# Kernel tuning notes

Hardware: AMD Instinct MI355X
Metric: run time of the kernel (lower is better)

## Reference

```python
"""One inference step of a 2-layer hybrid decoder trunk for a prompt group and a sample group sharing the same weights.

Layer (post-norm, DeepNorm residual scaling, adaLN conditioning):
  u  = x*(1+scale1(c)) + shift1(c)
  [mLSTM heads | dilated-window attention heads] = split(u @ w_in)   (one combined input projection)
  x  = LayerNorm(ALPHA*x + (1+gate1(c)) * (concat(head groups) @ w_out))
  u2 = x*(1+scale2(c)) + shift2(c)
  x  = LayerNorm(ALPHA*x + (1+gate2(c)) * ConvFFN(u2))
ConvFFN: (silu(causal_dwconv3(u2 @ W_g)) * (u2 @ W_v)) @ W_down.

Inputs:
  x_prompt (BATCH, SEQ, D_MODEL), x_sample (DEC_BATCH, DEC_SEQ, D_MODEL)
  cache_k_win, cache_v_win (DEPTH, DEC_BATCH, min(MAX_WINDOW, PAST_LEN), H_A, HEAD_DIM)  rotated keys / values of the last positions
  state_C (DEPTH, DEC_BATCH, H_M, DK_M, DV_M)  stabilised mLSTM matrix memory (stored key-major, C^T)
  state_n (DEPTH, DEC_BATCH, H_M, DK_M), state_m (DEPTH, DEC_BATCH, H_M)
  state_conv (DEPTH, DEC_BATCH, CONV_W-1, D_FF)  last up-projected gate rows of the ConvFFN
  c_prompt (BATCH, D_MODEL), c_sample (DEC_BATCH, D_MODEL), then weights stacked over DEPTH.
Returns tuple:
  y_prompt (BATCH, SEQ, D_MODEL), y_sample (DEC_BATCH, DEC_SEQ, D_MODEL),
  k_win_prompt, v_win_prompt (DEPTH, BATCH, min(MAX_WINDOW, SEQ), H_A, HEAD_DIM),
  C_prompt (DEPTH, BATCH, H_M, DK_M, DV_M), n_prompt (DEPTH, BATCH, H_M, DK_M), m_prompt (DEPTH, BATCH, H_M),
  conv_prompt (DEPTH, BATCH, CONV_W-1, D_FF),
  k_win_sample, v_win_sample (DEPTH, DEC_BATCH, DEC_SEQ, H_A, HEAD_DIM)  (new rows),
  C_sample, n_sample, m_sample (updated states, leading DEC_BATCH), conv_sample (DEPTH, DEC_BATCH, CONV_W-1, D_FF).
"""
import functools
import jax
import jax.numpy as jnp
from jax import lax

D_MODEL = 2048
BATCH = 1
SEQ = 8192
DEPTH = 2
DEC_BATCH = 32
DEC_SEQ = 8
PAST_LEN = 8192

HEAD_DIM = 128
N_HEADS_TOTAL = D_MODEL // HEAD_DIM
H_M = N_HEADS_TOTAL // 2
H_A = N_HEADS_TOTAL - H_M
DK_M = HEAD_DIM // 2
DV_M = HEAD_DIM
MLSTM_CHUNK = 64
DILATIONS = ((128, 1), (512, 4), (2048, 16))
MAX_WINDOW = 2048
ATT_BLOCK = 128
ROPE_THETA = 10000.0
D_FF = 5632
CONV_W = 3
ALPHA = (2 * DEPTH) ** 0.25
BETA = (8 * DEPTH) ** -0.25
LN_EPS = 1e-5
HEAD_NORM_EPS = 1e-6
IN_SIZES = (H_M * DK_M, H_M * DK_M, H_M * DV_M, H_M * DV_M, H_M, H_M,
            H_A * HEAD_DIM, H_A * HEAD_DIM, H_A * HEAD_DIM)
D_IN = sum(IN_SIZES)


def _layer_norm(x, g, b):
    xf = x.astype(jnp.float32)
    mu = jnp.mean(xf, -1, keepdims=True)
    var = jnp.mean(jnp.square(xf - mu), -1, keepdims=True)
    y = (xf - mu) * lax.rsqrt(var + LN_EPS) * g.astype(jnp.float32) + b.astype(jnp.float32)
    return y.astype(x.dtype)


def _rope(x, pos):
    half = HEAD_DIM // 2
    inv = ROPE_THETA ** (-jnp.arange(half, dtype=jnp.float32) / half)
    ang = pos.astype(jnp.float32)[:, None] * inv[None, :]
    cos = jnp.cos(ang)[None, :, None, :]
    sin = jnp.sin(ang)[None, :, None, :]
    xf = x.astype(jnp.float32)
    x1, x2 = xf[..., :half], xf[..., half:]
    return jnp.concatenate([x1 * cos - x2 * sin, x2 * cos + x1 * sin], -1).astype(x.dtype)


def _split_cols(p):
    outs, start = [], 0
    for n in IN_SIZES:
        outs.append(p[..., start:start + n])
        start += n
    return outs


def _project_in(u, w_in, b_gate, pos):
    B, T, _ = u.shape
    f32 = jnp.float32
    qm, km, vm, om, ig, fg, qa, ka, va = _split_cols(u @ w_in)
    qm = qm.reshape(B, T, H_M, DK_M).astype(f32)
    km = km.reshape(B, T, H_M, DK_M).astype(f32) * (DK_M ** -0.5)
    vm = vm.reshape(B, T, H_M, DV_M).astype(f32)
    ig = ig.astype(f32) + b_gate[0].astype(f32)
    lf = jax.nn.log_sigmoid(fg.astype(f32) + b_gate[1].astype(f32))
    qa = _rope(qa.reshape(B, T, H_A, HEAD_DIM), pos)
    ka = _rope(ka.reshape(B, T, H_A, HEAD_DIM), pos)
    va = va.reshape(B, T, H_A, HEAD_DIM)
    return qm, km, vm, om, ig, lf, qa, ka, va


def _mlstm_chunk(carry, inp):
    C0, n0, m0 = carry
    q, k, v, ig, lf = inp
    L = q.shape[1]
    b = jnp.cumsum(lf, axis=1)
    causal = jnp.arange(L)[:, None] >= jnp.arange(L)[None, :]
    dmat = b[:, :, None] - b[:, None] + ig[:, None]
    dmat = jnp.where(causal[None, :, :, None], dmat, -jnp.inf)
    m_inter = b + m0[:, None]
    m = jnp.maximum(m_inter, dmat.max(axis=2))
    w = jnp.exp(dmat - m[:, :, None])
    g = jnp.exp(m_inter - m)
    s = jnp.einsum('bthk,bshk->btsh', q, k) * w
    num = g[..., None] * jnp.einsum('bthk,bhkv->bthv', q, C0) + jnp.einsum('btsh,bshv->bthv', s, v)
    den = g * jnp.einsum('bthk,bhk->bth', q, n0) + s.sum(2)
    h = num / jnp.maximum(jnp.abs(den), jnp.exp(-m))[..., None]
    a = b[:, -1:] - b + ig
    m_end = jnp.maximum(b[:, -1] + m0, a.max(1))
    ws = jnp.exp(a - m_end[:, None])
    g_end = jnp.exp(b[:, -1] + m0 - m_end)
    C1 = g_end[..., None, None] * C0 + jnp.einsum('bsh,bshk,bshv->bhkv', ws, k, v)
    n1 = g_end[..., None] * n0 + jnp.einsum('bsh,bshk->bhk', ws, k)
    return (C1, n1, m_end), h


def _mlstm_prompt(q, k, v, ig, lf):
    B, S = q.shape[:2]
    L = MLSTM_CHUNK
    NC = S // L

    def chunks(x):
        return jnp.moveaxis(x.reshape((B, NC, L) + x.shape[2:]), 1, 0)

    f32 = jnp.float32
    init = (jnp.zeros((B, H_M, DK_M, DV_M), f32), jnp.zeros((B, H_M, DK_M), f32), jnp.zeros((B, H_M), f32))
    state, h = lax.scan(_mlstm_chunk, init, (chunks(q), chunks(k), chunks(v), chunks(ig), chunks(lf)))
    h = jnp.moveaxis(h, 0, 1).reshape(B, S, H_M, DV_M)
    return h, state


def _dilated_branch_prompt(q, k, v, window, dil):
    B, S, H, D = q.shape
    U = S // dil
    nb = -(-U // ATT_BLOCK)
    Up = nb * ATT_BLOCK

    def sub(x):
        return jnp.transpose(x.reshape(B, U, dil, H, D), (0, 2, 1, 3, 4))

    qs = jnp.pad(sub(q), ((0, 0), (0, 0), (0, Up - U), (0, 0), (0, 0))).reshape(B, dil, nb, ATT_BLOCK, H, D)

    def kwin(x):
        xp = jnp.pad(sub(x), ((0, 0), (0, 0), (ATT_BLOCK, Up - U), (0, 0), (0, 0)))
        xp = xp.reshape(B, dil, nb + 1, ATT_BLOCK, H, D)
        return jnp.concatenate([xp[:, :, :-1], xp[:, :, 1:]], axis=3)

    ks, vs = kwin(k), kwin(v)
    s = jnp.einsum('bgnqhd,bgnkhd->bgnhqk', qs, ks)
    qi = jnp.arange(ATT_BLOCK)[:, None]
    ki = jnp.arange(2 * ATT_BLOCK)[None, :]
    dist = qi + ATT_BLOCK - ki
    key_sub = jnp.arange(nb)[:, None, None] * ATT_BLOCK - ATT_BLOCK + ki[None]
    valid = (dist >= 0) & (dist <= window // dil) & (key_sub >= 0)
    s = jnp.where(valid[:, None], s, -jnp.inf)
    m = s.max(-1)
    p = jnp.exp(s - m[..., None])
    den = p.sum(-1)
    num = jnp.einsum('bgnhqk,bgnkhd->bgnqhd', p, vs)

    def unsub(y):
        y = y.reshape((B, dil, Up) + y.shape[4:])[:, :, :U]
        y = jnp.moveaxis(y, 1, 2)
        return y.reshape((B, S) + y.shape[3:])

    return unsub(num), unsub(jnp.swapaxes(m, -1, -2)), unsub(jnp.swapaxes(den, -1, -2))


def _dilated_branch_sample(q, k_all, v_all, window, dil):
    T = q.shape[1]
    n_buf = k_all.shape[1] - T
    J = window // dil + 1
    idx = n_buf + jnp.arange(T)[:, None] - dil * jnp.arange(J)[None, :]
    valid = idx >= 0
    idxc = jnp.maximum(idx, 0)
    kg = k_all[:, idxc]
    vg = v_all[:, idxc]
    s = jnp.einsum('bthd,btjhd->bthj', q, kg)
    s = jnp.where(valid[None, :, None, :], s, -jnp.inf)
    m = s.max(-1)
    p = jnp.exp(s - m[..., None])
    den = p.sum(-1)
    num = jnp.einsum('bthj,btjhd->bthd', p, vg)
    return num, m, den


def _combine(parts):
    M = parts[0][1]
    for _, m, _ in parts[1:]:
        M = jnp.maximum(M, m)
    num, m0, den0 = parts[0]
    w0 = jnp.exp(m0 - M)
    acc_num = w0[..., None] * num
    acc_den = w0 * den0
    for num, m, den in parts[1:]:
        w = jnp.exp(m - M)
        acc_num = acc_num + w[..., None] * num
        acc_den = acc_den + w * den
    return acc_num / acc_den[..., None]


def _mixer_merge(h, om, g_head, att, w_out):
    B, T = h.shape[:2]
    hn = h * lax.rsqrt(jnp.mean(h * h, -1, keepdims=True) + HEAD_NORM_EPS) * g_head.astype(jnp.float32)
    hm = hn.reshape(B, T, H_M * DV_M) * jax.nn.sigmoid(om.astype(jnp.float32))
    cat = jnp.concatenate([hm, att.reshape(B, T, H_A * HEAD_DIM)], -1).astype(w_out.dtype)
    return cat @ w_out


def _conv_ffn(u, buf, w_up, conv_w, conv_b, w_down):
    T = u.shape[1]
    gv = u @ w_up
    g, v = gv[..., :D_FF], gv[..., D_FF:]
    gp = jnp.concatenate([buf.astype(g.dtype), g], axis=1)
    acc = gp[:, 0:T] * conv_w[0]
    for j in range(1, CONV_W):
        acc = acc + gp[:, j:j + T] * conv_w[j]
    a = jax.nn.silu(acc + conv_b) * v
    return a @ w_down, gp[:, T:]


def _prompt_core(qm, km, vm, ig, lf, qa, ka, va):
    S = qm.shape[1]
    h, (C, n, m) = _mlstm_prompt(qm, km, vm, ig, lf)
    q = qa.astype(jnp.float32) * (HEAD_DIM ** -0.5)
    k = ka.astype(jnp.float32)
    v = va.astype(jnp.float32)
    att = _combine([_dilated_branch_prompt(q, k, v, w, d) for (w, d) in DILATIONS])
    wp = min(MAX_WINDOW, S)
    return h, att, (ka[:, S - wp:], va[:, S - wp:], C, n, m)


def _sample_core(qm, km, vm, ig, lf, qa, ka, va, cache_k, cache_v, C0, n0, m0):
    f32 = jnp.float32
    (C, n, m), h = _mlstm_chunk((C0.astype(f32), n0.astype(f32), m0.astype(f32)), (qm, km, vm, ig, lf))
    q = qa.astype(f32) * (HEAD_DIM ** -0.5)
    k_all = jnp.concatenate([cache_k.astype(f32), ka.astype(f32)], axis=1)
    v_all = jnp.concatenate([cache_v.astype(f32), va.astype(f32)], axis=1)
    att = _combine([_dilated_branch_sample(q, k_all, v_all, w, d) for (w, d) in DILATIONS])
    return h, att, (ka, va, C, n, m)


def _trunk_layer(x, c, pos, core, conv_buf, w_ada, b_ada, w_in, b_gate, g_head, w_out,
                 ln1_g, ln1_b, w_up, conv_w, conv_b, w_down, ln2_g, ln2_b):
    mod = (jax.nn.silu(c) @ w_ada + b_ada)[:, None, :]
    sh1, sc1, gt1, sh2, sc2, gt2 = jnp.split(mod, 6, axis=-1)
    u = x * (1 + sc1) + sh1
    qm, km, vm, om, ig, lf, qa, ka, va = _project_in(u, w_in, b_gate, pos)
    h, att, mix_state = core(qm, km, vm, ig, lf, qa, ka, va)
    mix = _mixer_merge(h, om, g_head, att, w_out)
    x = _layer_norm(ALPHA * x + (1 + gt1) * mix, ln1_g, ln1_b)
    u2 = x * (1 + sc2) + sh2
    f, new_buf = _conv_ffn(u2, conv_buf, w_up, conv_w, conv_b, w_down)
    x = _layer_norm(ALPHA * x + (1 + gt2) * f, ln2_g, ln2_b)
    return x, mix_state, new_buf


def setup_inputs(seed: int = 0) -> dict:
    key = jax.random.key(seed)
    ks = jax.random.split(key, 32)
    f32 = jnp.float32

    def nrm(k, shape, s):
        return s * jax.random.normal(k, shape, f32)

    wb = min(MAX_WINDOW, PAST_LEN)
    b_gate = jnp.stack([nrm(ks[0], (DEPTH, H_M), 0.1),
                        jnp.linspace(3.0, 6.0, H_M, dtype=f32)[None, :] + nrm(ks[1], (DEPTH, H_M), 0.1)], axis=1)
    return {
        'x_prompt': nrm(ks[2], (BATCH, SEQ, D_MODEL), 1.0),
        'x_sample': nrm(ks[3], (DEC_BATCH, DEC_SEQ, D_MODEL), 1.0),
        'cache_k_win': nrm(ks[4], (DEPTH, DEC_BATCH, wb, H_A, HEAD_DIM), 1.0),
        'cache_v_win': nrm(ks[5], (DEPTH, DEC_BATCH, wb, H_A, HEAD_DIM), 1.0),
        'state_C': nrm(ks[6], (DEPTH, DEC_BATCH, H_M, DK_M, DV_M), 1.0),
        'state_n': nrm(ks[7], (DEPTH, DEC_BATCH, H_M, DK_M), 1.0),
        'state_m': nrm(ks[8], (DEPTH, DEC_BATCH, H_M), 1.0),
        'state_conv': nrm(ks[9], (DEPTH, DEC_BATCH, CONV_W - 1, D_FF), 1.0),
        'c_prompt': nrm(ks[10], (BATCH, D_MODEL), 1.0),
        'c_sample': nrm(ks[11], (DEC_BATCH, D_MODEL), 1.0),
        'w_ada': nrm(ks[12], (DEPTH, D_MODEL, 6 * D_MODEL), 0.1 * D_MODEL ** -0.5),
        'b_ada': nrm(ks[13], (DEPTH, 6 * D_MODEL), 0.02),
        'w_in': nrm(ks[14], (DEPTH, D_MODEL, D_IN), D_MODEL ** -0.5),
        'b_gate': b_gate,
        'g_head': 1.0 + nrm(ks[15], (DEPTH, H_M, DV_M), 0.02),
        'w_out': nrm(ks[16], (DEPTH, D_MODEL, D_MODEL), BETA * D_MODEL ** -0.5),
        'ln1_g': 1.0 + nrm(ks[17], (DEPTH, D_MODEL), 0.02),
        'ln1_b': nrm(ks[18], (DEPTH, D_MODEL), 0.02),
        'w_up': nrm(ks[19], (DEPTH, D_MODEL, 2 * D_FF), D_MODEL ** -0.5),
        'conv_w': nrm(ks[20], (DEPTH, CONV_W, D_FF), CONV_W ** -0.5),
        'conv_b': nrm(ks[21], (DEPTH, D_FF), 0.02),
        'w_down': nrm(ks[22], (DEPTH, D_FF, D_MODEL), BETA * (2.0 / (D_FF + D_MODEL)) ** 0.5),
        'ln2_g': 1.0 + nrm(ks[23], (DEPTH, D_MODEL), 0.02),
        'ln2_b': nrm(ks[24], (DEPTH, D_MODEL), 0.02),
    }


def reference(x_prompt, x_sample, cache_k_win, cache_v_win, state_C, state_n, state_m, state_conv,
              c_prompt, c_sample, w_ada, b_ada, w_in, b_gate, g_head, w_out, ln1_g, ln1_b,
              w_up, conv_w, conv_b, w_down, ln2_g, ln2_b):
    B, S = x_prompt.shape[:2]
    T = x_sample.shape[1]
    pos_p = jnp.arange(S, dtype=jnp.int32)
    pos_s = PAST_LEN + jnp.arange(T, dtype=jnp.int32)
    xp, xs = x_prompt, x_sample
    kp_l, vp_l, Cp_l, np_l, mp_l, bp_l = [], [], [], [], [], []
    ks_l, vs_l, Cs_l, ns_l, ms_l, bs_l = [], [], [], [], [], []
    for l in range(DEPTH):
        wl = (w_ada[l], b_ada[l], w_in[l], b_gate[l], g_head[l], w_out[l], ln1_g[l], ln1_b[l],
              w_up[l], conv_w[l], conv_b[l], w_down[l], ln2_g[l], ln2_b[l])
        buf0 = jnp.zeros((B, CONV_W - 1, D_FF), xp.dtype)
        xp, (kp, vp, Cp, n_p, mp), bp = _trunk_layer(xp, c_prompt, pos_p, _prompt_core, buf0, *wl)
        core_s = functools.partial(_sample_core, cache_k=cache_k_win[l], cache_v=cache_v_win[l],
                                   C0=state_C[l], n0=state_n[l], m0=state_m[l])
        xs, (ksn, vsn, Cs, n_s, ms), bs = _trunk_layer(xs, c_sample, pos_s, core_s, state_conv[l], *wl)
        kp_l.append(kp); vp_l.append(vp); Cp_l.append(Cp); np_l.append(n_p); mp_l.append(mp); bp_l.append(bp)
        ks_l.append(ksn); vs_l.append(vsn); Cs_l.append(Cs); ns_l.append(n_s); ms_l.append(ms); bs_l.append(bs)
    return (xp, xs,
            jnp.stack(kp_l), jnp.stack(vp_l), jnp.stack(Cp_l), jnp.stack(np_l), jnp.stack(mp_l), jnp.stack(bp_l),
            jnp.stack(ks_l), jnp.stack(vs_l), jnp.stack(Cs_l), jnp.stack(ns_l), jnp.stack(ms_l), jnp.stack(bs_l))
```

## Files before the change

kernel.hip:

```cpp
#include <hip/hip_runtime.h>
#include <cstdio>
#include <cstdint>
namespace pg8 {
#define PG8_LAS __attribute__((address_space(3)))
typedef unsigned short bf16_t;
typedef short bf16x8 __attribute__((ext_vector_type(8)));
typedef float f32x4 __attribute__((ext_vector_type(4)));
typedef unsigned u32x4 __attribute__((ext_vector_type(4)));
constexpr int BM = 256, BK = 64, HALF = 128, HTB = HALF * BK * 2  , STAGE_BYTES = 8 * HTB, NXCD = 8, WGM = 8;

__host__ __device__ __forceinline__ int lds_byte(int r, int c) { const int st = (r >> 4) * 2 + (c >> 5), rr = r & 15, cc = c & 31, ob = rr * 64 + cc * 2; return st * 1024 + (ob ^ (((ob >> 9) & 1) << 5)); }
__host__ __device__ __forceinline__ void stage_rc(int b, int& R, int& C) { const int st = b / 1024, sb = b % 1024, swz = sb ^ (((sb >> 9) & 1) << 5); R = (st >> 1) * 16 + swz / 64; C = (st & 1) * 32 + (swz % 64) / 2; }
__host__ __device__ __forceinline__ int perm32(int rho) { const int n = rho >> 4, i = rho & 15; return 8 * (i >> 2) + 4 * n + (i & 3); }

struct Unit { int pm, pn, ks; };
struct Gemm { const bf16_t* A; const bf16_t* Bt; int M, N, K, ld; };

struct StaticOrder {
    int nM, nN, nwg, G, c;
    __host__ __device__ void init(int M, int N, int G_, int c_) { nM = M / BM; nN = N / BM; nwg = nM * nN; G = G_; c = c_; }
    __host__ __device__ bool next(int i, Unit& u) const {
        const long L = (long)i * G + c; if (L >= nwg) return false;
        int wgid = (int)L; { const int q = nwg / NXCD, r = nwg % NXCD, xcd = wgid % NXCD, off = wgid / NXCD; wgid = (xcd < r ? xcd * (q + 1) : r * (q + 1) + (xcd - r) * q) + off; }
        const int nig = WGM * nN, gid = wgid / nig, fm = gid * WGM, gsz = (nM - fm) < WGM ? (nM - fm) : WGM;
        u.pm = fm + ((wgid % nig) % gsz); u.pn = (wgid % nig) / gsz; u.ks = 0; return true;
    }
    __device__ __forceinline__ void a_ready(const Unit&) const {}
    __device__ __forceinline__ void done(const Unit&) const {}
};

__device__ __forceinline__ unsigned cvt_pk_bf16(float lo, float hi) { unsigned r; asm volatile("v_cvt_pk_bf16_f32 %0, %1, %2" : "=v"(r) : "v"(lo), "v"(hi)); return r; }
template <class Epi, class Sched, bool ALIGN_EPI = false, bool SP2 = false>
__device__ __forceinline__ void gemm_phase(PG8_LAS unsigned char* lds, const Gemm g, const Sched& S, const Epi& E) {
    int tid_ = threadIdx.x; asm volatile("" : "+v"(tid_));
    const int tid = tid_, wid = __builtin_amdgcn_readfirstlane(tid >> 6), lane = tid & 63, wr = wid >> 2, wc = wid & 3, fr = lane & 15, fq = lane >> 4;
    const int K = g.K, nt = K / BK;
    unsigned voffA[2], voffB[2];
#pragma unroll
    for (int i = 0; i < 2; ++i) { int R, C; stage_rc(tid * 16 + i * 8192, R, C); const int Rb = Epi::PERM ? ((R & ~31) + perm32(R & 31)) : R;
        voffA[i] = (unsigned)(R * g.ld + C) * 2u; voffB[i] = (unsigned)(Rb * g.ld + C) * 2u; }
    const size_t kstep = (size_t)(BK * 2);
    const size_t hstep = (size_t)HALF * g.ld * 2;
    const size_t tstep = 2 * hstep;
    const unsigned ldsw = (unsigned)wid * 1024u;
    const int aoff = lds_byte(wr * 64 + fr, fq * 8), boff = lds_byte(wc * 32 + fr, fq * 8);
#define PG8_SA(b, h) (((b) * 2 + (h)) * HTB)
#define PG8_SB(b, h) ((4 + (b) * 2 + (h)) * HTB)
#define PG8_STAGE(bufoff, gbase, voff) do { _Pragma("unroll") for (int _i = 0; _i < 2; ++_i) \
        __builtin_amdgcn_global_load_lds((const unsigned*)((const char*)(gbase) + (voff)[_i]), (PG8_LAS unsigned*)(lds + (bufoff) + ldsw + _i * 8192), 16, 0, 0); } while (0)
#define PG8_LDA(dst, b, h) do { _Pragma("unroll") for (int m = 0; m < 4; ++m) _Pragma("unroll") for (int k = 0; k < 2; ++k) dst[m][k] = *(const PG8_LAS bf16x8*)(lds + PG8_SA(b, h) + aoff + m * 2048 + k * 1024); } while (0)
#define PG8_LDB(dst, b, h) do { _Pragma("unroll") for (int n = 0; n < 2; ++n) _Pragma("unroll") for (int k = 0; k < 2; ++k) dst[n][k] = *(const PG8_LAS bf16x8*)(lds + PG8_SB(b, h) + boff + n * 2048 + k * 1024); } while (0)
#define PG8_MMA(ai, bj, At, Bt) do { __builtin_amdgcn_s_setprio(1); _Pragma("unroll") for (int m = 0; m < 4; ++m) _Pragma("unroll") for (int n = 0; n < 2; ++n) _Pragma("unroll") for (int k = 0; k < 2; ++k) \
        acc[ai][bj][m][n] = __builtin_amdgcn_mfma_f32_16x16x32_bf16(Bt[n][k], At[m][k], acc[ai][bj][m][n], 0, 0, 0); __builtin_amdgcn_s_setprio(0); } while (0)
#define PG8_WAIT_V(n) asm volatile("s_waitcnt vmcnt(" #n ")" ::: "memory")
#define PG8_WAIT_L(n) asm volatile("s_waitcnt lgkmcnt(" #n ")" ::: "memory")
#define PG8_BAR __builtin_amdgcn_s_barrier()
#define PG8_SCHED __builtin_amdgcn_sched_barrier(0)
    Unit cur, nxt; int ui = 0;
    if (!S.next(0, cur)) return;
    f32x4 acc[2][2][4][2];
#pragma unroll
    for (int a = 0; a < 2; ++a)
#pragma unroll
        for (int b = 0; b < 2; ++b)
#pragma unroll
            for (int m = 0; m < 4; ++m)
#pragma unroll
                for (int n = 0; n < 2; ++n) acc[a][b][m][n] = (f32x4){0.f, 0.f, 0.f, 0.f};
    bf16x8 At[4][2], B0[2][2], B1[2][2];
    const char* cA = (const char*)g.A + (size_t)cur.pm * tstep + (size_t)cur.ks * K * 2; const char* cB = (const char*)g.Bt + (size_t)cur.pn * tstep + (size_t)cur.ks * K * 2;
    S.a_ready(cur);
    if constexpr (SP2) {
        PG8_STAGE(PG8_SB(0, 0), cB, voffB); PG8_STAGE(PG8_SB(0, 1), cB + hstep, voffB); PG8_STAGE(PG8_SA(0, 0), cA, voffA); PG8_STAGE(PG8_SA(0, 1), cA + hstep, voffA);
        if (wr == 1) PG8_BAR;
        PG8_WAIT_V(2); PG8_BAR;
        PG8_STAGE(PG8_SB(1, 0), cB + kstep, voffB); PG8_STAGE(PG8_SA(1, 0), cA + kstep, voffA); PG8_STAGE(PG8_SB(1, 1), cB + hstep + kstep, voffB);
        PG8_WAIT_V(6); PG8_BAR;
    } else {
        PG8_STAGE(PG8_SB(0, 0), cB, voffB); PG8_STAGE(PG8_SA(0, 0), cA, voffA); PG8_STAGE(PG8_SB(0, 1), cB + hstep, voffB); PG8_STAGE(PG8_SA(0, 1), cA + hstep, voffA);
        if (wr == 1) PG8_BAR;
        PG8_WAIT_V(4); PG8_BAR;
        PG8_STAGE(PG8_SB(1, 0), cB + kstep, voffB); PG8_STAGE(PG8_SA(1, 0), cA + kstep, voffA); PG8_STAGE(PG8_SB(1, 1), cB + hstep + kstep, voffB);
        PG8_WAIT_V(6); PG8_BAR;
    }
    for (;;) {
        const bool has_next = S.next(ui + 1, nxt);
        const char* nA = has_next ? (const char*)g.A + (size_t)nxt.pm * tstep + (size_t)nxt.ks * K * 2 : cA; const char* nB = has_next ? (const char*)g.Bt + (size_t)nxt.pn * tstep + (size_t)nxt.ks * K * 2 : cB;
        for (int t = 0; t < nt; t += 2) {
            const bool last = (t == nt - 2);
            const char* a1 = cA + (size_t)(t + 1) * kstep;
            const char* a2 = last ? nA : cA + (size_t)(t + 2) * kstep; const char* b2 = last ? nB : cB + (size_t)(t + 2) * kstep;
            const char* a3 = a2 + kstep; const char* b3 = b2 + kstep;
            if (last && has_next) S.a_ready(nxt);
            if constexpr (SP2) {
            PG8_LDB(B0, 0, 0); PG8_LDB(B1, 0, 1); PG8_SCHED; PG8_LDA(At, 0, 0); PG8_STAGE(PG8_SA(1, 1), a1 + hstep, voffA);
            PG8_WAIT_V(8); PG8_WAIT_L(0); PG8_BAR; PG8_MMA(0, 0, At, B0); PG8_MMA(0, 1, At, B1); PG8_BAR; PG8_SCHED;
            PG8_LDA(At, 0, 1); PG8_STAGE(PG8_SB(0, 0), b2, voffB); PG8_STAGE(PG8_SB(0, 1), b2 + hstep, voffB); PG8_STAGE(PG8_SA(0, 0), a2, voffA);
            PG8_WAIT_V(8); PG8_WAIT_L(0); PG8_BAR; PG8_MMA(1, 0, At, B0); PG8_MMA(1, 1, At, B1); PG8_BAR; PG8_SCHED;
            PG8_LDB(B0, 1, 0); PG8_LDB(B1, 1, 1); PG8_SCHED; PG8_LDA(At, 1, 0); PG8_STAGE(PG8_SA(0, 1), a2 + hstep, voffA);
            PG8_WAIT_V(8); PG8_WAIT_L(0); PG8_BAR; PG8_MMA(0, 0, At, B0); PG8_MMA(0, 1, At, B1); PG8_BAR; PG8_SCHED;
            PG8_LDA(At, 1, 1); PG8_STAGE(PG8_SB(1, 0), b3, voffB); PG8_STAGE(PG8_SB(1, 1), b3 + hstep, voffB); PG8_STAGE(PG8_SA(1, 0), a3, voffA);
            PG8_WAIT_V(8); PG8_WAIT_L(0); PG8_BAR; PG8_MMA(1, 0, At, B0); PG8_MMA(1, 1, At, B1); PG8_BAR; PG8_SCHED;
            } else {
            PG8_LDB(B0, 0, 0); PG8_SCHED; PG8_LDA(At, 0, 0); PG8_STAGE(PG8_SA(1, 1), a1 + hstep, voffA);
            PG8_WAIT_L(8); PG8_BAR; PG8_WAIT_L(0); PG8_MMA(0, 0, At, B0); PG8_BAR; PG8_SCHED;
            PG8_LDB(B1, 0, 1); PG8_STAGE(PG8_SB(0, 0), b2, voffB);
            PG8_BAR; PG8_WAIT_L(0); PG8_MMA(0, 1, At, B1); PG8_BAR;
            PG8_LDA(At, 0, 1); PG8_STAGE(PG8_SA(0, 0), a2, voffA);
            PG8_BAR; PG8_WAIT_L(0); PG8_MMA(1, 0, At, B0); PG8_BAR; PG8_SCHED;
            PG8_STAGE(PG8_SB(0, 1), b2 + hstep, voffB);
            PG8_WAIT_V(6); PG8_BAR; PG8_MMA(1, 1, At, B1); PG8_BAR;
            PG8_LDB(B0, 1, 0); PG8_SCHED; PG8_LDA(At, 1, 0); PG8_STAGE(PG8_SA(0, 1), a2 + hstep, voffA);
            PG8_WAIT_L(8); PG8_BAR; PG8_WAIT_L(0); PG8_MMA(0, 0, At, B0); PG8_BAR; PG8_SCHED;
            PG8_LDB(B1, 1, 1); PG8_STAGE(PG8_SB(1, 0), b3, voffB);
            PG8_BAR; PG8_WAIT_L(0); PG8_MMA(0, 1, At, B1); PG8_BAR;
            PG8_LDA(At, 1, 1); PG8_STAGE(PG8_SA(1, 0), a3, voffA);
            PG8_BAR; PG8_WAIT_L(0); PG8_MMA(1, 0, At, B0); PG8_BAR; PG8_SCHED;
            PG8_STAGE(PG8_SB(1, 1), b3 + hstep, voffB);
            PG8_WAIT_V(6); PG8_BAR; PG8_MMA(1, 1, At, B1); PG8_BAR;
            }
        }
        if constexpr (ALIGN_EPI) { if (wr == 0) PG8_BAR; }
        if constexpr (!Epi::AFTER_DRAIN) { E(acc, cur, wr, wc, fr, fq); S.done(cur); }
        if (!has_next) break;
#pragma unroll
        for (int a = 0; a < 2; ++a)
#pragma unroll
            for (int b = 0; b < 2; ++b)
#pragma unroll
                for (int m = 0; m < 4; ++m)
#pragma unroll
                    for (int n = 0; n < 2; ++n) acc[a][b][m][n] = (f32x4){0.f, 0.f, 0.f, 0.f};
        cur = nxt; cA = nA; cB = nB; ++ui;
        if constexpr (ALIGN_EPI) { if (wr == 1) PG8_BAR; }
    }
    PG8_WAIT_V(0);
    if constexpr (!ALIGN_EPI) { if (wr == 0) PG8_BAR; }
    PG8_BAR;
    if constexpr (Epi::AFTER_DRAIN) { E.fused(acc, cur, wr, wc, fr, fq, lds, wid, lane); S.done(cur); }
#undef PG8_SA
#undef PG8_SB
#undef PG8_STAGE
#undef PG8_LDA
#undef PG8_LDB
#undef PG8_MMA
#undef PG8_WAIT_V
#undef PG8_WAIT_L
#undef PG8_BAR
#undef PG8_SCHED
}
}

#define DI __device__ __forceinline__
#define GAS __attribute__((address_space(1)))
#define LAS __attribute__((address_space(3)))
typedef unsigned short bf16;
typedef float f32x4 __attribute__((ext_vector_type(4)));
typedef float f32x16 __attribute__((ext_vector_type(16)));
typedef short bf16x8 __attribute__((ext_vector_type(8)));
typedef short s16x4 __attribute__((ext_vector_type(4)));
typedef unsigned u32x4 __attribute__((ext_vector_type(4)));
typedef unsigned u32x2 __attribute__((ext_vector_type(2)));
typedef GAS unsigned gu32;
#define RLX_AGENT __ATOMIC_RELAXED, __HIP_MEMORY_SCOPE_AGENT
#define LDS_WAIT() asm volatile("s_waitcnt lgkmcnt(0)" ::: "memory")
#define VM_WAIT() asm volatile("s_waitcnt vmcnt(0)" ::: "memory")

constexpr int DM = 2048, SEQ = 8192, NSMP = 256, MR = SEQ + NSMP, DFF = 5632, NUP = 2 * DFF, NINP = 6144, DIN = 6160, NMOD = 6 * DM, PW = 6144;
constexpr int NCH = 128, LCH = 64, NHM = 8, NUNIT = NCH * NHM;
constexpr float ALPHA_RES = 1.4142135623730951f;
constexpr float QSCALE = 0.12751743082459868f;
constexpr float LOG2E = 1.4426950408889634f;
constexpr int NWAVES = 8, NTHR = 512;

constexpr size_t O_XP = 0, O_XS = 16777216, O_KP = 17301504, O_VP = 21495808, O_CP = 25690112, O_NP = 25821184, O_MP = 25822208, O_BP = 25822224,
                 O_KS = 25844752, O_VS = 26369040, O_CS = 26893328, O_NS = 31087632, O_MS = 31120400, O_BS = 31120912, O_END = 31841808;

constexpr size_t al256(size_t x) { return (x + 255) & ~(size_t)255; }
constexpr size_t WS_CTL = 0, CTL_ZERO_BYTES = 1u << 20;
constexpr size_t WS_MOD  = CTL_ZERO_BYTES;
constexpr size_t WS_ROPE = WS_MOD  + al256((size_t)2 * 33 * NMOD * 4);
constexpr size_t WS_WIN  = WS_ROPE + al256((size_t)2 * 8200 * 64 * 4);
constexpr size_t WS_WOUT = WS_WIN  + (size_t)2 * NINP * DM * 2;
constexpr size_t WS_WUP  = WS_WOUT + (size_t)2 * DM * DM * 2;
constexpr size_t WS_WDN  = WS_WUP  + (size_t)2 * NUP * DM * 2;
constexpr size_t WS_U    = WS_WDN  + (size_t)2 * DM * DFF * 2;
constexpr size_t WS_P    = WS_U    + (size_t)MR * DM * 2;
constexpr size_t WS_IG   = WS_P    + (size_t)MR * PW * 2;
constexpr size_t WS_LF   = WS_IG   + al256((size_t)MR * 8 * 4);
constexpr size_t WS_SCAL = WS_LF   + al256((size_t)MR * 8 * 4);
constexpr size_t WS_DCT  = WS_SCAL + (size_t)NUNIT * 192 * 4;
constexpr size_t WS_CST  = WS_DCT  + al256((size_t)NUNIT * 129 * 64 * 4);
constexpr size_t WS_MST  = WS_CST  + (size_t)NUNIT * 160 * 64 * 2;
constexpr size_t WS_OPART= WS_MST  + al256((size_t)NUNIT * 4);
constexpr size_t WS_ML   = WS_OPART+ (size_t)3 * SEQ * 1024 * 2;
constexpr size_t WS_CAT  = WS_ML   + (size_t)3 * SEQ * 8 * 2 * 4;
constexpr size_t WS_Y    = WS_CAT  + (size_t)MR * DM * 2;
constexpr size_t WS_XA   = WS_Y    + (size_t)MR * DM * 4;
constexpr size_t WS_XR   = WS_XA   + (size_t)MR * DM * 4;
constexpr size_t WS_GV   = WS_XR   + (size_t)MR * DM * 4;
constexpr size_t WS_ACT  = WS_GV   + (size_t)MR * NUP * 2;
constexpr size_t WS_SLAB = WS_ACT  + (size_t)MR * DFF * 2;
constexpr size_t WS_END  = WS_SLAB + (size_t)11 * NSMP * DM * 4;
constexpr int CW_BAR = 4096;
constexpr int CW_Q = 131072;

constexpr int RING_BYTES = 131072, LDSCTL_OFF = RING_BYTES, MISC_OFF = LDSCTL_OFF + 320, LDS_BYTES = 147456;

DI unsigned f2bf(float f) { unsigned u = __builtin_bit_cast(unsigned, f); return (u + 0x7fffu + ((u >> 16) & 1u)) >> 16; }
DI unsigned pk2(float lo, float hi) { return f2bf(lo) | (f2bf(hi) << 16); }
DI float bf2f(unsigned b) { return __builtin_bit_cast(float, b << 16); }
DI float bflo(unsigned w) { return __builtin_bit_cast(float, w << 16); }
DI float bfhi(unsigned w) { return __builtin_bit_cast(float, w & 0xffff0000u); }
DI f32x4 ld4(const float* p) { return *(const GAS f32x4*)p; }
DI void st4(float* p, f32x4 v) { *(GAS f32x4*)p = v; }
DI u32x4 ld16(const void* p) { return *(const GAS u32x4*)p; }
DI void st16(void* p, u32x4 v) { *(GAS u32x4*)p = v; }
DI u32x2 ld8(const void* p) { return *(const GAS u32x2*)p; }
DI void st8(void* p, u32x2 v) { *(GAS u32x2*)p = v; }
DI float ldf(const float* p) { return *(const GAS float*)p; }
DI void stf(float* p, float v) { *(GAS float*)p = v; }
DI bf16x8 ldfrag(const bf16* p) { return __builtin_bit_cast(bf16x8, *(const GAS u32x4*)p); }
DI float fexp2(float x) { return __builtin_amdgcn_exp2f(x); }
DI float fexp(float x) { return __builtin_amdgcn_exp2f(x * LOG2E); }
DI float frcp(float x) { return __builtin_amdgcn_rcpf(x); }
DI float sigmoidf_(float x) { return frcp(1.f + fexp(-x)); }
DI float siluf_(float x) { return x * sigmoidf_(x); }
DI float logsigmoidf_(float v) { const float e = fexp(-fabsf(v)); return fminf(v, 0.f) - __logf(1.f + e); }
DI int crow(int reg, int h) { return (reg & 3) + 8 * (reg >> 2) + 4 * h; }
DI f32x16 zero16() { f32x16 z; for (int i = 0; i < 16; ++i) z[i] = 0.f; return z; }
#define MFMA32(a, b, c) __builtin_amdgcn_mfma_f32_32x32x16_bf16((a), (b), (c), 0, 0, 0)
DI float wave_sum(float v) {
#pragma unroll
    for (int o = 1; o < 64; o <<= 1) v += __shfl_xor(v, o);
    return v;
}
DI float wave_max(float v) {
#pragma unroll
    for (int o = 1; o < 64; o <<= 1) v = fmaxf(v, __shfl_xor(v, o));
    return v;
}
DI bf16x8 pack_step(const f32x16& x, int s) {
    u32x4 p; p[0] = pk2(x[8 * s], x[8 * s + 1]); p[1] = pk2(x[8 * s + 2], x[8 * s + 3]); p[2] = pk2(x[8 * s + 4], x[8 * s + 5]); p[3] = pk2(x[8 * s + 6], x[8 * s + 7]);
    return __builtin_bit_cast(bf16x8, p);
}
DI bf16x8 tr_pair(unsigned tile, int pitch, int s0, int s1, int cbase, int lane) {
    const int i = lane & 15, q = i >> 2, p = i & 3, cb = (lane >> 4) & 1;
    const unsigned a0 = tile + (unsigned)((s0 + q) * pitch + (cbase + 16 * cb + 4 * p) * 2);
    const unsigned a1 = tile + (unsigned)((s1 + q) * pitch + (cbase + 16 * cb + 4 * p) * 2);
    s16x4 lo, hi;
    asm volatile("ds_read_b64_tr_b16 %0, %2\n\tds_read_b64_tr_b16 %1, %3\n\ts_waitcnt lgkmcnt(0)" : "=&v"(lo), "=&v"(hi) : "v"(a0), "v"(a1) : "memory");
    return __builtin_shufflevector(lo, hi, 0, 1, 2, 3, 4, 5, 6, 7);
}

DI int mod_row(int row) { return row < SEQ ? 0 : 1 + ((row - SEQ) >> 3); }

DI int win_src_col(int nb) {
    const int n0 = nb * 32;
    if (n0 < 3072) return n0;
    if (n0 < 5120) {
        const int which = (n0 - 3072) / 1024, rel = (n0 - 3072) % 1024, tile = rel / 256, j0 = rel % 256;
        const int bj = j0 / 128, h2 = (j0 % 128) / 64, ib = (j0 % 64) / 32;
        return 3088 + which * 1024 + (2 * tile + h2) * 128 + bj * 64 + 32 * ib;
    }
    return 5136 + (n0 - 5120);
}
DI void transpose_item(const float* W, int N, int K, bf16* WT, int drow0, int scol0, int k0, LAS float* scr, int lane) {
#pragma unroll 8
    for (int i = 0; i < 32; ++i) { const int kk = 2 * i + (lane >> 5); scr[kk * 33 + (lane & 31)] = ldf(W + (size_t)(k0 + kk) * N + scol0 + (lane & 31)); }
    LDS_WAIT();
    const int c = lane & 7;
#pragma unroll
    for (int j = 0; j < 4; ++j) { const int n = (lane >> 3) + 8 * j; const LAS float* s = scr + (8 * c) * 33 + n;
        u32x4 o; o.x = pk2(s[0 * 33], s[1 * 33]); o.y = pk2(s[2 * 33], s[3 * 33]); o.z = pk2(s[4 * 33], s[5 * 33]); o.w = pk2(s[6 * 33], s[7 * 33]);
        st16(WT + (size_t)(drow0 + n) * K + k0 + 8 * c, o); }
    LDS_WAIT();
}
constexpr int IT_IN = 32 * 192, IT_OUT = 32 * 64, IT_UP = 32 * 352, IT_DN = 88 * 64, IT_LAYER = IT_IN + IT_OUT + IT_UP + IT_DN;

DI void p0_weights(const float* w_in, const float* w_out, const float* w_up, const float* w_down, unsigned char* ws, LAS unsigned char* lds, int gw, int ngw, int wave, int lane) {
    LAS float* scr = (LAS float*)(lds + wave * 16384);
    for (int it = gw; it < 2 * IT_LAYER; it += ngw) {
        const int l = it / IT_LAYER; int r = it % IT_LAYER;
        if (r < IT_IN) { const int kb = r / 192, nb = r % 192;
            transpose_item(w_in + (size_t)l * DM * DIN, DIN, DM, (bf16*)(ws + WS_WIN) + (size_t)l * NINP * DM, nb * 32, win_src_col(nb), kb * 64, scr, lane); continue; }
        r -= IT_IN;
        if (r < IT_OUT) { const int kb = r / 64, nb = r % 64;
            transpose_item(w_out + (size_t)l * DM * DM, DM, DM, (bf16*)(ws + WS_WOUT) + (size_t)l * DM * DM, nb * 32, nb * 32, kb * 64, scr, lane); continue; }
        r -= IT_OUT;
        if (r < IT_UP) { const int kb = r / 352, nb = r % 352;
            transpose_item(w_up + (size_t)l * DM * NUP, NUP, DM, (bf16*)(ws + WS_WUP) + (size_t)l * NUP * DM, nb * 32, nb * 32, kb * 64, scr, lane); continue; }
        r -= IT_UP;
        { const int kb = r / 64, nb = r % 64;
            transpose_item(w_down + (size_t)l * DFF * DM, DM, DFF, (bf16*)(ws + WS_WDN) + (size_t)l * DM * DFF, nb * 32, nb * 32, kb * 64, scr, lane); }
    }
}
DI void p0_rope(float* cosT, float* sinT, int gt, int ngt) {
    for (int e = gt; e < 8200 * 64; e += ngt) {
        const int pos = e >> 6, i = e & 63;
        double inv = 1.0;
        if (i & 1) inv *= 0.8659643233600653;
        if (i & 2) inv *= 0.7498942093324559;
        if (i & 4) inv *= 0.5623413251903491;
        if (i & 8) inv *= 0.31622776601683794;
        if (i & 16) inv *= 0.1;
        if (i & 32) inv *= 0.01;
        double rev = (double)pos * inv * 0.15915494309189535;
        rev = rev - __builtin_rint(rev);
        const float fr = (float)rev;
        stf(cosT + e, __builtin_amdgcn_cosf(fr)); stf(sinT + e, __builtin_amdgcn_sinf(fr));
    }
}
DI void p0_mod(const float* c_prompt, const float* c_sample, const float* w_ada, const float* b_ada, float* MOD, LAS unsigned char* lds, int bid, int G, int tid, int wave, int lane) {
    LAS float* cpl = (LAS float*)(lds + 65536);
    LAS float* red = (LAS float*)(lds + 65536 + 8192);
    const int h = lane >> 5, r31 = lane & 31, kbase = 256 * wave;
    for (int i = tid; i < DM; i += NTHR) cpl[i] = siluf_(ldf(c_prompt + i));
    __syncthreads();
    for (int item = bid; item < 768; item += G) {
        const int l = item / 384, n0 = (item % 384) * 32;
        const float* W = w_ada + (size_t)l * DM * NMOD + n0 + r31;
        f32x16 acc = zero16(); float pacc = 0.f;
#pragma unroll 4
        for (int ks = 0; ks < 16; ++ks) { const int k0 = kbase + 16 * ks + 8 * h; float w[8];
#pragma unroll
            for (int j = 0; j < 8; ++j) w[j] = ldf(W + (size_t)(k0 + j) * NMOD);
            const float* cp = c_sample + (size_t)r31 * DM + k0; const f32x4 ca = ld4(cp), cb = ld4(cp + 4);
            u32x4 pa; pa.x = pk2(siluf_(ca.x), siluf_(ca.y)); pa.y = pk2(siluf_(ca.z), siluf_(ca.w)); pa.z = pk2(siluf_(cb.x), siluf_(cb.y)); pa.w = pk2(siluf_(cb.z), siluf_(cb.w));
            u32x4 p; p.x = pk2(w[0], w[1]); p.y = pk2(w[2], w[3]); p.z = pk2(w[4], w[5]); p.w = pk2(w[6], w[7]);
            acc = MFMA32(__builtin_bit_cast(bf16x8, pa), __builtin_bit_cast(bf16x8, p), acc);
            const LAS f32x4* cq = (const LAS f32x4*)(cpl + k0); const f32x4 c0 = cq[0], c1 = cq[1];
            pacc += c0.x * w[0] + c0.y * w[1] + c0.z * w[2] + c0.w * w[3] + c1.x * w[4] + c1.y * w[5] + c1.z * w[6] + c1.w * w[7]; }
        pacc += __shfl_xor(pacc, 32);
#pragma unroll
        for (int reg = 0; reg < 16; ++reg) red[(wave * 33 + 1 + crow(reg, h)) * 32 + r31] = acc[reg];
        if (h == 0) red[(wave * 33) * 32 + r31] = pacc;
        __syncthreads();
        for (int i = tid; i < 33 * 32; i += NTHR) { const int r = i >> 5, c = i & 31; float s = 0.f;
#pragma unroll
            for (int w = 0; w < 8; ++w) s += red[(w * 33 + r) * 32 + c];
            stf(MOD + ((size_t)l * 33 + r) * NMOD + n0 + c, s + ldf(b_ada + (size_t)l * NMOD + n0 + c)); }
        __syncthreads();
    }
}
DI void load_gate_w(const float* w_in_l, LAS float* Wg, int tid) {
    for (int i = tid; i < DM * 16; i += NTHR) { const int k = i >> 4, c = i & 15; Wg[c * DM + k] = ldf(w_in_l + (size_t)k * DIN + 3072 + c); }
}
DI void gate_row(const f32x4 (&v)[8], const LAS float* Wg, const float* bgate, float* IG, float* LF, int row, int lane) {
    float p[16];
#pragma unroll
    for (int c = 0; c < 16; ++c) { float a = 0.f;
#pragma unroll
        for (int j = 0; j < 8; ++j) { const f32x4 w = *(const LAS f32x4*)(Wg + c * DM + 256 * j + 4 * lane); a += v[j].x * w.x + v[j].y * w.y + v[j].z * w.z + v[j].w * w.w; }
        p[c] = a; asm volatile("" ::: "memory"); }
    float q[8], r[4], t2[2], t1;
    { const bool hi = (lane & 32) != 0;
#pragma unroll
      for (int i = 0; i < 8; ++i) { const float keep = hi ? p[8 + i] : p[i], send = hi ? p[i] : p[8 + i]; q[i] = keep + __shfl_xor(send, 32); } }
    { const bool hi = (lane & 16) != 0;
#pragma unroll
      for (int i = 0; i < 4; ++i) { const float keep = hi ? q[4 + i] : q[i], send = hi ? q[i] : q[4 + i]; r[i] = keep + __shfl_xor(send, 16); } }
    { const bool hi = (lane & 8) != 0;
#pragma unroll
      for (int i = 0; i < 2; ++i) { const float keep = hi ? r[2 + i] : r[i], send = hi ? r[i] : r[2 + i]; t2[i] = keep + __shfl_xor(send, 8); } }
    { const bool hi = (lane & 4) != 0; const float keep = hi ? t2[1] : t2[0], send = hi ? t2[0] : t2[1]; t1 = keep + __shfl_xor(send, 4); }
    t1 += __shfl_xor(t1, 2); t1 += __shfl_xor(t1, 1);
    if ((lane & 3) == 0) { const int c = (lane >> 2) & 15;
        const float x = t1 + ldf(bgate + c);
        if (c < 8) stf(IG + (size_t)row * 8 + c, x); else stf(LF + (size_t)row * 8 + (c - 8), logsigmoidf_(x)); }
}
DI void row_load(const float* p, f32x4 (&v)[8], int lane) {
#pragma unroll
    for (int j = 0; j < 8; ++j) v[j] = ld4(p + 4 * lane + 256 * j);
}
DI void modulate_fin(f32x4 (&v)[8], const float* sh, const float* sc, bf16* urow, const LAS float* Wg, const float* bgate, float* IG, float* LF, int row, int lane) {
#pragma unroll
    for (int j = 0; j < 8; ++j) { const int col = 4 * lane + 256 * j; const f32x4 a = ld4(sc + col), b = ld4(sh + col);
        v[j] = v[j] * (a + 1.f) + b; u32x2 o; o.x = pk2(v[j].x, v[j].y); o.y = pk2(v[j].z, v[j].w); st8(urow + col, o); }
    gate_row(v, Wg, bgate, IG, LF, row, lane);
}
DI void ln_fin(f32x4 (&v)[8], const float* g, const float* b, float* xo, const float* sh, const float* sc, bf16* urow,
               const LAS float* Wg, bool gates, const float* bgate, float* IG, float* LF, int row, int lane) {
    float s = 0.f;
#pragma unroll
    for (int j = 0; j < 8; ++j) s += (v[j].x + v[j].y) + (v[j].z + v[j].w);
    const float mean = wave_sum(s) * (1.f / DM); float s2 = 0.f;
#pragma unroll
    for (int j = 0; j < 8; ++j) { v[j] = v[j] - mean; s2 += (v[j].x * v[j].x + v[j].y * v[j].y) + (v[j].z * v[j].z + v[j].w * v[j].w); }
    const float rstd = 1.f / sqrtf(wave_sum(s2) * (1.f / DM) + 1e-5f);
#pragma unroll
    for (int j = 0; j < 8; ++j) { const int col = 4 * lane + 256 * j; const f32x4 gg = ld4(g + col), bb = ld4(b + col); const f32x4 o = v[j] * rstd * gg + bb; st4(xo + col, o);
        if (urow) { const f32x4 a = ld4(sc + col), c = ld4(sh + col); v[j] = o * (a + 1.f) + c; u32x2 w; w.x = pk2(v[j].x, v[j].y); w.y = pk2(v[j].z, v[j].w); st8(urow + col, w); } }
    if (gates) gate_row(v, Wg, bgate, IG, LF, row, lane);
}
DI void slab_row_load(const float* slab, int nslab, const float* res, const float* gate, f32x4 (&v)[8], int lane) {
#pragma unroll
    for (int j = 0; j < 8; ++j) { const int col = 4 * lane + 256 * j; f32x4 a = ld4(slab + col);
        for (int q = 1; q < nslab; ++q) a += ld4(slab + (size_t)q * NSMP * DM + col);
        v[j] = ld4(res + col) * ALPHA_RES + (ld4(gate + col) + 1.f) * a; }
}
#define XB_TMO      128
#define XB_XCNT(j)  (256  + 64 * (j))
#define XB_XSUB(j)  (1280 + 64 * (j))
#define XB_XGEN(j)  (2304 + 64 * (j))
#define XB_TOP      3328
#define XB_TOPGEN   3392
#define XCD_BAR_WORDS 3456
#define XB_SPIN_CAP (1u << 18)

__device__ __forceinline__ unsigned xb_ld(unsigned* p)              { return __hip_atomic_load(p, __ATOMIC_RELAXED, __HIP_MEMORY_SCOPE_AGENT); }
__device__ __forceinline__ unsigned xb_add(unsigned* p, unsigned v) { return __hip_atomic_fetch_add(p, v, __ATOMIC_RELAXED, __HIP_MEMORY_SCOPE_AGENT); }
__device__ __forceinline__ unsigned xb_xcc_id() { return (unsigned)__builtin_amdgcn_s_getreg((3 << 11) | 20) & 0xFu; }
#define XB_SPIN(cond, bar) do { unsigned _sp = 0; while (cond) { __builtin_amdgcn_s_sleep(1); \
    if ((++_sp & 255u) == 0u) { if (xb_ld(&(bar)[XB_TMO])) break; if (_sp > XB_SPIN_CAP) { atomicAdd(&(bar)[XB_TMO], 1u); break; } } } } while (0)

struct XcdBarrier {
    unsigned* bar; unsigned x;
    volatile LAS unsigned* st;
};

__device__ __forceinline__ XcdBarrier xcd_barrier_post(unsigned* bar, volatile LAS unsigned* st) {
    XcdBarrier b; b.bar = bar; b.x = xb_xcc_id(); b.st = st;
    if (threadIdx.x == 0) (void)xb_add(&bar[XB_XCNT(b.x)], 1u);
    return b;
}
__device__ __forceinline__ void xcd_barrier_complete(unsigned* bar, unsigned x, unsigned& nloc, unsigned& nx) {
    const unsigned G = gridDim.x * gridDim.y * gridDim.z;
    unsigned sum, cnt, mine, sp = 0u;
    for (;;) {
        sum = 0u; cnt = 0u; mine = 0u;
#pragma unroll
        for (unsigned j = 0; j < 16; ++j) { const unsigned c = xb_ld(&bar[XB_XCNT(j)]); sum += c; cnt += (c > 0u) ? 1u : 0u; mine = (j == x) ? c : mine; }
        if (sum == G) break;
        __builtin_amdgcn_s_sleep(1);
        if ((++sp & 255u) == 0u) { if (xb_ld(&bar[XB_TMO])) break; if (sp > XB_SPIN_CAP) { atomicAdd(&bar[XB_TMO], 1u); break; } }
    }
    nloc = mine > 0u ? mine : 1u; nx = cnt > 0u ? cnt : 1u;
}

__device__ __forceinline__ void xcd_barrier(const XcdBarrier& b) {
    asm volatile("s_waitcnt vmcnt(0)" ::: "memory");
    __syncthreads();
    if (threadIdx.x == 0) {
        unsigned* bar = b.bar;
        __builtin_amdgcn_s_waitcnt(0);
        unsigned nloc = b.st[0], nx = b.st[1];
        if (nloc == 0u) { xcd_barrier_complete(bar, b.x, nloc, nx); b.st[0] = nloc; b.st[1] = nx; }
        const unsigned old = xb_add(&bar[XB_XSUB(b.x)], 1u);
        const unsigned gen = old / nloc;
        if (old + 1u == (gen + 1u) * nloc) {
            __builtin_amdgcn_fence(__ATOMIC_RELEASE, "agent");
            asm volatile("s_waitcnt vmcnt(0)" ::: "memory");
            const unsigned og = xb_add(&bar[XB_TOP], 1u);
            const unsigned tg = og / nx;
            if (og + 1u == (tg + 1u) * nx) xb_add(&bar[XB_TOPGEN], 1u);
            else XB_SPIN(xb_ld(&bar[XB_TOPGEN]) == tg, bar);
            __builtin_amdgcn_fence(__ATOMIC_ACQUIRE, "agent");
            xb_add(&bar[XB_XGEN(b.x)], 1u);
            asm volatile("s_waitcnt vmcnt(0)" ::: "memory");
        } else {
            XB_SPIN(xb_ld(&bar[XB_XGEN(b.x)]) == gen, bar);
            __builtin_amdgcn_fence(__ATOMIC_ACQUIRE, "agent");
            asm volatile("s_waitcnt vmcnt(0)" ::: "memory");
        }
    }
    __syncthreads();
}

DI u32x4 pack8(f32x4 a, f32x4 b) { u32x4 w; w.x = pg8::cvt_pk_bf16(a[0], a[1]); w.y = pg8::cvt_pk_bf16(a[2], a[3]); w.z = pg8::cvt_pk_bf16(b[0], b[1]); w.w = pg8::cvt_pk_bf16(b[2], b[3]); return w; }

struct EpiIn {
    static constexpr bool PERM = true, AFTER_DRAIN = false;
    unsigned char* wsb; float* outb; int l;
    DI void operator()(const f32x4 (&acc)[2][2][4][2], const pg8::Unit& u, int wr, int wc, int fr, int fq) const {
        bf16* P = (bf16*)(wsb + WS_P); const float* cosT = (const float*)(wsb + WS_ROPE); const float* sinT = cosT + 8200 * 64;
        float* kp = outb + O_KP + (size_t)l * 2048 * 1024; float* vp = outb + O_VP + (size_t)l * 2048 * 1024; float* ks = outb + O_KS + (size_t)l * NSMP * 1024; float* vs = outb + O_VS + (size_t)l * NSMP * 1024;
        const int pn = u.pn, rowb = u.pm * 256 + wr * 64 + fr;
        if (pn < 12 || pn >= 20) {
            const float sc = (pn == 2 || pn == 3) ? 0.125f : 1.f;
            const int colP = (pn < 12 ? pn * 256 : 5120 + (pn - 20) * 256) + wc * 32 + 8 * fq;
#pragma unroll
            for (int ai = 0; ai < 2; ++ai)
#pragma unroll
                for (int m = 0; m < 4; ++m) { const int row = rowb + ai * 128 + m * 16; bf16* rp = P + (size_t)row * PW + colP;
                    float* o = nullptr;
                    if (pn >= 20) { if (row >= SEQ) o = vs + (size_t)(row - SEQ) * 1024; else if (row >= SEQ - 2048) o = vp + (size_t)(row - (SEQ - 2048)) * 1024; }
#pragma unroll
                    for (int bj = 0; bj < 2; ++bj) { st16(rp + bj * 128, pack8(acc[ai][bj][m][0] * sc, acc[ai][bj][m][1] * sc));
                        if (o) { float* oc = o + (pn - 20) * 256 + bj * 128 + wc * 32 + 8 * fq; st4(oc, acc[ai][bj][m][0]); st4(oc + 4, acc[ai][bj][m][1]); } } }
        } else {
            const bool isq = pn < 16; const int tile = (pn - 12) & 3, head = 2 * tile + (wc >> 1), i0 = 32 * (wc & 1) + 8 * fq;
            const float qs = isq ? QSCALE : 1.f;
            const int colP = (isq ? 3072 : 4096) + head * 128 + i0;
#pragma unroll
            for (int ai = 0; ai < 2; ++ai)
#pragma unroll
                for (int m = 0; m < 4; ++m) { const int row = rowb + ai * 128 + m * 16; const int pos = row < SEQ ? row : SEQ + ((row - SEQ) & 7);
                    const f32x4 c0 = ld4(cosT + pos * 64 + i0), c1 = ld4(cosT + pos * 64 + i0 + 4), s0 = ld4(sinT + pos * 64 + i0), s1 = ld4(sinT + pos * 64 + i0 + 4);
                    const f32x4 x1a = acc[ai][0][m][0], x1b = acc[ai][0][m][1], x2a = acc[ai][1][m][0], x2b = acc[ai][1][m][1];
                    const f32x4 o1a = (x1a * c0 - x2a * s0) * qs, o1b = (x1b * c1 - x2b * s1) * qs, o2a = (x2a * c0 + x1a * s0) * qs, o2b = (x2b * c1 + x1b * s1) * qs;
                    bf16* rp = P + (size_t)row * PW + colP; st16(rp, pack8(o1a, o1b)); st16(rp + 64, pack8(o2a, o2b));
                    if (!isq) { float* o = nullptr; if (row >= SEQ) o = ks + (size_t)(row - SEQ) * 1024; else if (row >= SEQ - 2048) o = kp + (size_t)(row - (SEQ - 2048)) * 1024;
                        if (o) { o += head * 128 + i0; st4(o, o1a); st4(o + 4, o1b); st4(o + 64, o2a); st4(o + 68, o2b); } }
                    asm volatile("" ::: "memory"); }
        }
    }
};
struct EpiRes {
    static constexpr bool PERM = false, AFTER_DRAIN = false;
    float* Y; const float* resP; const float* gate; float* slab;
    DI void operator()(const f32x4 (&acc)[2][2][4][2], const pg8::Unit& u, int wr, int wc, int fr, int fq) const {
        const int rowb = u.pm * 256 + wr * 64 + fr, col0 = u.pn * 256 + wc * 32 + 4 * fq;
        if (u.pm >= 32) {
#pragma unroll
            for (int ai = 0; ai < 2; ++ai)
#pragma unroll
                for (int m = 0; m < 4; ++m) { float* sp = slab + ((size_t)u.ks * NSMP + (wr * 64 + fr + ai * 128 + m * 16)) * DM + col0;
#pragma unroll
                    for (int bj = 0; bj < 2; ++bj)
#pragma unroll
                        for (int n = 0; n < 2; ++n) st4(sp + bj * 128 + n * 16, acc[ai][bj][m][n]); }
            return;
        }
#pragma unroll
        for (int ai = 0; ai < 2; ++ai)
#pragma unroll
            for (int m = 0; m < 4; ++m) { const int row = rowb + ai * 128 + m * 16;
                const float* res = resP + (size_t)row * DM; const float* gp = gate; float* yp = Y + (size_t)row * DM;
#pragma unroll
                for (int bj = 0; bj < 2; ++bj)
#pragma unroll
                    for (int n = 0; n < 2; ++n) { const int col = col0 + bj * 128 + n * 16; const f32x4 r = ld4(res + col), g = ld4(gp + col);
                        st4(yp + col, r * ALPHA_RES + (g + 1.f) * acc[ai][bj][m][n]); }
                asm volatile("" ::: "memory"); }
    }
};
struct EpiUp {
    static constexpr bool PERM = true, AFTER_DRAIN = false;
    bf16* GV; float* bp; float* bs;
    DI void operator()(const f32x4 (&acc)[2][2][4][2], const pg8::Unit& u, int wr, int wc, int fr, int fq) const {
        const int rowb = u.pm * 256 + wr * 64 + fr, colb = u.pn * 256 + wc * 32 + 8 * fq;
#pragma unroll
        for (int ai = 0; ai < 2; ++ai)
#pragma unroll
            for (int m = 0; m < 4; ++m) { const int row = rowb + ai * 128 + m * 16; bf16* rp = GV + (size_t)row * NUP + colb;
                float* o = nullptr;
                if (u.pn < 22) { if (row < SEQ) { if (row >= SEQ - 2) o = bp + (size_t)(row - (SEQ - 2)) * DFF; } else { const int t = (row - SEQ) & 7; if (t >= 6) o = bs + ((size_t)((row - SEQ) >> 3) * 2 + (t - 6)) * DFF; } }
#pragma unroll
                for (int bj = 0; bj < 2; ++bj) { st16(rp + bj * 128, pack8(acc[ai][bj][m][0], acc[ai][bj][m][1]));
                    if (o) { st4(o + colb + bj * 128, acc[ai][bj][m][0]); st4(o + colb + bj * 128 + 4, acc[ai][bj][m][1]); } } }
    }
};

constexpr int VPITCH = 272, KPITCH = 144;

DI void attn_prompt_unit(const bf16* P, bf16* OP, float* ML, int u, LAS unsigned char* lds, unsigned ldsbase, int wave, int lane) {
    const int br = u >> 8, rem = u & 255, head = rem >> 5, blk = rem & 31;
    const int ld = 2 * br;
    const int sb = blk * 8 + wave, nbl = 8 - ld;
    const int r = sb >> nbl, u0 = (sb & ((1 << nbl) - 1)) << 5;
    const int r31 = lane & 31, h = lane >> 5;
    const unsigned vt = ldsbase + (unsigned)wave * (32 * VPITCH); LAS unsigned char* vtp = lds + wave * (32 * VPITCH);
    const int tokq = ((u0 + r31) << ld) + r;
    bf16x8 Qf[8];
    { const bf16* qp = P + (size_t)tokq * PW + 3072 + head * 128 + 8 * h;
#pragma unroll
      for (int ks = 0; ks < 8; ++ks) Qf[ks] = ldfrag(qp + 16 * ks); }
    f32x16 O[4];
#pragma unroll
    for (int d = 0; d < 4; ++d) O[d] = zero16();
    float mrun = -1e30f, lrun = 0.f;
    for (int jt = 0; jt < 5; ++jt) {
        const int ub = u0 - 128 + 32 * jt;
        if (ub < 0) continue;
        const bf16* kp = P + (size_t)(((ub + r31) << ld) + r) * PW + 4096 + head * 128 + 8 * h;
        bf16x8 Kf[8];
#pragma unroll
        for (int ks = 0; ks < 8; ++ks) Kf[ks] = ldfrag(kp + 16 * ks);
        u32x4 vst[8];
#pragma unroll
        for (int i = 0; i < 8; ++i) { const int row = 4 * i + (lane >> 4), ch = lane & 15; vst[i] = ld16(P + (size_t)(((ub + row) << ld) + r) * PW + 5120 + head * 128 + ch * 8); }
        f32x16 S = zero16();
#pragma unroll
        for (int ks = 0; ks < 8; ++ks) S = MFMA32(Kf[ks], Qf[ks], S);
#pragma unroll
        for (int i = 0; i < 8; ++i) { const int row = 4 * i + (lane >> 4), ch = lane & 15; *(LAS u32x4*)(vtp + row * VPITCH + ch * 16) = vst[i]; }
        float tmax = -INFINITY;
#pragma unroll
        for (int reg = 0; reg < 16; ++reg) { const int kk = crow(reg, h); const bool ok = (jt == 0) ? (kk >= r31) : ((jt == 4) ? (kk <= r31) : true);
            S[reg] = ok ? S[reg] : -INFINITY; tmax = fmaxf(tmax, S[reg]); }
        tmax = fmaxf(tmax, __shfl_xor(tmax, 32));
        const float mnew = fmaxf(mrun, tmax), alpha = fexp2(mrun - mnew); mrun = mnew;
        float psum = 0.f;
#pragma unroll
        for (int reg = 0; reg < 16; ++reg) { S[reg] = fexp2(S[reg] - mnew); psum += S[reg]; }
        psum += __shfl_xor(psum, 32);
        lrun = lrun * alpha + psum;
#pragma unroll
        for (int d = 0; d < 4; ++d) O[d] = O[d] * alpha;
        const bf16x8 P0 = pack_step(S, 0), P1 = pack_step(S, 1);
        LDS_WAIT();
#pragma unroll
        for (int d = 0; d < 4; ++d) {
            const bf16x8 A0 = tr_pair(vt, VPITCH, 4 * h, 8 + 4 * h, 32 * d, lane);
            O[d] = MFMA32(A0, P0, O[d]);
            const bf16x8 A1 = tr_pair(vt, VPITCH, 16 + 4 * h, 24 + 4 * h, 32 * d, lane);
            O[d] = MFMA32(A1, P1, O[d]);
        }
    }
    const float inv = 1.f / lrun;
    bf16* op = OP + ((size_t)br * SEQ + tokq) * 1024 + head * 128;
#pragma unroll
    for (int d = 0; d < 4; ++d)
#pragma unroll
        for (int g = 0; g < 4; ++g) { u32x2 w; w.x = pk2(O[d][4 * g] * inv, O[d][4 * g + 1] * inv); w.y = pk2(O[d][4 * g + 2] * inv, O[d][4 * g + 3] * inv); st8(op + 32 * d + 8 * g + 4 * h, w); }
    if (h == 0) { float* mp = ML + (((size_t)br * SEQ + tokq) * 8 + head) * 2; stf(mp, mrun); stf(mp + 1, lrun); }
}

DI void mlstm_m1_item(const bf16* P, const float* IG, const float* LF, float* SCAL, float* DCT, int it, LAS unsigned char* lds, unsigned ldsbase, int wave, int lane) {
    const int half = wave >> 2, wq = wave & 3, unit = it * 2 + half, c = unit >> 3, hd = unit & 7, row0 = c * LCH;
    const int hoff = half * 32768;
    LAS unsigned char* Vt = lds + hoff; LAS unsigned char* Kt = lds + hoff + 64 * VPITCH; LAS float* sc = (LAS float*)(lds + hoff + 64 * VPITCH + 64 * KPITCH);
    const int r31 = lane & 31, h = lane >> 5, t256 = wq * 64 + lane;
    if (wq == 0) {
        const float lf = ldf(LF + (size_t)(row0 + lane) * 8 + hd), ig = ldf(IG + (size_t)(row0 + lane) * 8 + hd);
        float b = lf;
#pragma unroll
        for (int o = 1; o < 64; o <<= 1) { const float t = __shfl_up(b, o); if (lane >= o) b += t; }
        const float d = ig - b; float pm = d;
#pragma unroll
        for (int o = 1; o < 64; o <<= 1) { const float t = __shfl_up(pm, o); if (lane >= o) pm = fmaxf(pm, t); }
        const float pm63 = __shfl(pm, 63);
        sc[lane] = fexp(d - pm63);
        float* sp = SCAL + (size_t)unit * 192; stf(sp + lane, b); stf(sp + 64 + lane, d); stf(sp + 128 + lane, pm);
    }
#pragma unroll
    for (int i = 0; i < 4; ++i) { const int id = i * 256 + t256, row = id >> 4, ch = id & 15;
        *(LAS u32x4*)(Vt + row * VPITCH + ch * 16) = ld16(P + (size_t)(row0 + row) * PW + 1024 + hd * 128 + ch * 8); }
    __syncthreads();
#pragma unroll
    for (int i = 0; i < 2; ++i) { const int id = i * 256 + t256, row = id >> 3, ch = id & 7; const float w = sc[row];
        const u32x4 kv = ld16(P + (size_t)(row0 + row) * PW + 512 + hd * 64 + ch * 8); u32x4 o;
        o.x = pk2(bflo(kv.x) * w, bfhi(kv.x) * w); o.y = pk2(bflo(kv.y) * w, bfhi(kv.y) * w); o.z = pk2(bflo(kv.z) * w, bfhi(kv.z) * w); o.w = pk2(bflo(kv.w) * w, bfhi(kv.w) * w);
        *(LAS u32x4*)(Kt + row * KPITCH + ch * 16) = o; }
    __syncthreads();
    f32x16 a0 = zero16(), a1 = zero16();
    const unsigned vtb = ldsbase + hoff, ktb = ldsbase + hoff + 64 * VPITCH;
#pragma unroll
    for (int ks = 0; ks < 4; ++ks) {
        const bf16x8 A = tr_pair(vtb, VPITCH, 16 * ks + 8 * h, 16 * ks + 8 * h + 4, 32 * wq, lane);
        const bf16x8 B0 = tr_pair(ktb, KPITCH, 16 * ks + 8 * h, 16 * ks + 8 * h + 4, 0, lane);
        const bf16x8 B1 = tr_pair(ktb, KPITCH, 16 * ks + 8 * h, 16 * ks + 8 * h + 4, 32, lane);
        a0 = MFMA32(A, B0, a0); a1 = MFMA32(A, B1, a1);
    }
    float* dp = DCT + (size_t)unit * (129 * 64);
#pragma unroll
    for (int reg = 0; reg < 16; ++reg) { const int dv = 32 * wq + crow(reg, h); stf(dp + dv * 64 + r31, a0[reg]); stf(dp + dv * 64 + 32 + r31, a1[reg]); }
    if (wq == 1) { float s = 0.f;
#pragma unroll 8
        for (int r = 0; r < 64; ++r) s += bf2f(*(const LAS unsigned short*)(Kt + r * KPITCH + lane * 2));
        stf(dp + 128 * 64 + lane, s); }
    __syncthreads();
}

DI void mlstm_m2(const float* SCAL, const float* DCT, bf16* CST, float* MST, float* outC, float* outN, float* outM, int e) {
    const int hd = e / 8256, idx = e % 8256;
    float C = 0.f, m = 0.f;
#pragma unroll 4
    for (int c = 0; c < NCH; ++c) {
        const int unit = c * 8 + hd;
        const float Bc = ldf(SCAL + (size_t)unit * 192 + 63), pmc = ldf(SCAL + (size_t)unit * 192 + 191), Ac = Bc + pmc;
        const float dc = ldf(DCT + (size_t)unit * 8256 + idx);
        const float mn = fmaxf(Bc + m, Ac), f1 = fexp(Bc + m - mn), f2 = fexp(Ac - mn);
        *(GAS unsigned short*)(CST + (size_t)unit * (160 * 64) + idx) = (unsigned short)f2bf(C);
        if (idx == 0) stf(MST + unit, m);
        C = f1 * C + f2 * dc; m = mn;
    }
    const int row = idx >> 6, dk = idx & 63;
    if (row < 128) stf(outC + (size_t)hd * 8192 + dk * 128 + row, C); else stf(outN + hd * 64 + dk, C);
    if (idx == 0) stf(outM + hd, m);
}
DI void attn_combine(const bf16* OP, const float* ML, bf16* CAT, int e) {
    const int tok = e >> 7, c8 = e & 127, head = c8 >> 4;
    float m[3], l[3];
#pragma unroll
    for (int b = 0; b < 3; ++b) { const float* mp = ML + (((size_t)b * SEQ + tok) * 8 + head) * 2; m[b] = ldf(mp); l[b] = ldf(mp + 1); }
    const float M = fmaxf(m[0], fmaxf(m[1], m[2]));
    float w[3], ws = 0.f;
#pragma unroll
    for (int b = 0; b < 3; ++b) { w[b] = fexp2(m[b] - M) * l[b]; ws += w[b]; }
    const float inv = 1.f / ws; float o[8];
#pragma unroll
    for (int j = 0; j < 8; ++j) o[j] = 0.f;
#pragma unroll
    for (int b = 0; b < 3; ++b) { const u32x4 v = ld16(OP + ((size_t)b * SEQ + tok) * 1024 + c8 * 8); const float wb = w[b] * inv;
        o[0] += wb * bflo(v.x); o[1] += wb * bfhi(v.x); o[2] += wb * bflo(v.y); o[3] += wb * bfhi(v.y); o[4] += wb * bflo(v.z); o[5] += wb * bfhi(v.z); o[6] += wb * bflo(v.w); o[7] += wb * bfhi(v.w); }
    u32x4 r; r.x = pk2(o[0], o[1]); r.y = pk2(o[2], o[3]); r.z = pk2(o[4], o[5]); r.w = pk2(o[6], o[7]);
    st16(CAT + (size_t)tok * DM + 1024 + c8 * 8, r);
}

DI void mlstm_m3_item(const bf16* P, const float* SCAL, const bf16* CST, const float* MST, const float* ghead, bf16* CAT, int it, LAS unsigned char* lds, unsigned ldsbase, int wave, int lane) {
    const int slot = wave >> 1, tw = wave & 1, unit = it * 4 + slot, c = unit >> 3, hd = unit & 7, row0 = c * LCH;
    const int r31 = lane & 31, h = lane >> 5, t = 32 * tw + r31;
    LAS unsigned char* Vt = lds + slot * (64 * VPITCH); const unsigned vtb = ldsbase + slot * (64 * VPITCH);
    { const int t128 = tw * 64 + lane;
#pragma unroll
      for (int i = 0; i < 8; ++i) { const int id = i * 128 + t128, row = id >> 4, ch = id & 15;
          *(LAS u32x4*)(Vt + row * VPITCH + ch * 16) = ld16(P + (size_t)(row0 + row) * PW + 1024 + hd * 128 + ch * 8); } }
    const float* sp = SCAL + (size_t)unit * 192;
    const float mc = ldf(MST + unit), bt = ldf(sp + t), pmt = ldf(sp + 128 + t);
    const float Mt = fmaxf(mc, pmt), gt = fexp(mc - Mt);
    bf16x8 Qf[4], Qg[4];
    { const bf16* qp = P + (size_t)(row0 + t) * PW + hd * 64 + 8 * h;
#pragma unroll
      for (int ks = 0; ks < 4; ++ks) { const u32x4 q = ld16(qp + 16 * ks); Qf[ks] = __builtin_bit_cast(bf16x8, q); u32x4 g;
          g.x = pk2(bflo(q.x) * gt, bfhi(q.x) * gt); g.y = pk2(bflo(q.y) * gt, bfhi(q.y) * gt); g.z = pk2(bflo(q.z) * gt, bfhi(q.z) * gt); g.w = pk2(bflo(q.w) * gt, bfhi(q.w) * gt); Qg[ks] = __builtin_bit_cast(bf16x8, g); } }
    f32x16 acc[5];
#pragma unroll
    for (int d = 0; d < 5; ++d) acc[d] = zero16();
    { const bf16* cp = CST + (size_t)unit * (160 * 64) + (size_t)r31 * 64 + 8 * h;
#pragma unroll
      for (int d = 0; d < 5; ++d)
#pragma unroll
          for (int ks = 0; ks < 4; ++ks) acc[d] = MFMA32(ldfrag(cp + d * 32 * 64 + 16 * ks), Qg[ks], acc[d]); }
    __syncthreads();
    float rowsum = 0.f;
    for (int st = 0; st <= tw; ++st) {
        const bf16* kp = P + (size_t)(row0 + 32 * st + r31) * PW + 512 + hd * 64 + 8 * h;
        f32x16 S = zero16();
#pragma unroll
        for (int ks = 0; ks < 4; ++ks) S = MFMA32(ldfrag(kp + 16 * ks), Qf[ks], S);
#pragma unroll
        for (int g = 0; g < 4; ++g) { const f32x4 dv = ld4(sp + 64 + 32 * st + 8 * g + 4 * h);
#pragma unroll
            for (int e = 0; e < 4; ++e) { const int kk = 8 * g + 4 * h + e; const bool ok = (st < tw) || (kk <= r31);
                const float p = ok ? S[4 * g + e] * fexp(dv[e] - Mt) : 0.f; S[4 * g + e] = p; rowsum += p; } }
        const bf16x8 P0 = pack_step(S, 0), P1 = pack_step(S, 1);
#pragma unroll
        for (int d = 0; d < 4; ++d) {
            const bf16x8 A0 = tr_pair(vtb, VPITCH, 32 * st + 4 * h, 32 * st + 8 + 4 * h, 32 * d, lane);
            acc[d] = MFMA32(A0, P0, acc[d]);
            const bf16x8 A1 = tr_pair(vtb, VPITCH, 32 * st + 16 + 4 * h, 32 * st + 24 + 4 * h, 32 * d, lane);
            acc[d] = MFMA32(A1, P1, acc[d]);
        }
    }
    rowsum += __shfl_xor(rowsum, 32);
    const float qn = __shfl(acc[4][0], r31);
    const float den = qn + rowsum, dn = fmaxf(fabsf(den), fexp(-(bt + Mt))), inv = 1.f / dn;
    float ss = 0.f;
#pragma unroll
    for (int d = 0; d < 4; ++d)
#pragma unroll
        for (int reg = 0; reg < 16; ++reg) { acc[d][reg] *= inv; ss += acc[d][reg] * acc[d][reg]; }
    ss += __shfl_xor(ss, 32);
    const float rn = 1.f / sqrtf(ss * (1.f / 128.f) + 1e-6f);
    const bf16* omp = P + (size_t)(row0 + t) * PW + 2048 + hd * 128; bf16* cp = CAT + (size_t)(row0 + t) * DM + hd * 128;
#pragma unroll
    for (int d = 0; d < 4; ++d)
#pragma unroll
        for (int g = 0; g < 4; ++g) { const int dv0 = 32 * d + 8 * g + 4 * h; const f32x4 gh = ld4(ghead + hd * 128 + dv0); const u32x2 om = ld8(omp + dv0);
            const float o0 = acc[d][4 * g] * rn * gh.x * sigmoidf_(bflo(om.x)), o1 = acc[d][4 * g + 1] * rn * gh.y * sigmoidf_(bfhi(om.x));
            const float o2 = acc[d][4 * g + 2] * rn * gh.z * sigmoidf_(bflo(om.y)), o3 = acc[d][4 * g + 3] * rn * gh.w * sigmoidf_(bfhi(om.y));
            u32x2 w; w.x = pk2(o0, o1); w.y = pk2(o2, o3); st8(cp + dv0, w); }
    __syncthreads();
}

DI void sample_mlstm_unit(const bf16* P, const float* IG, const float* LF, const float* C0g, const float* n0g, const float* m0g, const float* ghead, bf16* CAT,
                          float* outC, float* outN, float* outM, int b, int hd, LAS unsigned char* lds, int tid, int wave, int lane) {
    LAS float* q = (LAS float*)lds;
    LAS float* k = q + 512;
    LAS float* v = k + 512;
    LAS float* S = v + 1024;
    LAS float* sb = S + 64;
    LAS float* sd = sb + 8;
    LAS float* sM = sd + 8;
    LAS float* sg = sM + 8;
    LAS float* sqn = sg + 8;
    LAS float* sdi = sqn + 8;
    LAS float* sss = sdi + 8;
    LAS float* skw = sss + 16;
    const int R0 = SEQ + 8 * b;
    { const int t = tid >> 6, dk = tid & 63;
      q[tid] = bf2f(*(const GAS unsigned short*)(P + (size_t)(R0 + t) * PW + hd * 64 + dk));
      k[tid] = bf2f(*(const GAS unsigned short*)(P + (size_t)(R0 + t) * PW + 512 + hd * 64 + dk));
#pragma unroll
      for (int i = 0; i < 2; ++i) { const int e = tid + 512 * i, tt = e >> 7, dv = e & 127; v[e] = bf2f(*(const GAS unsigned short*)(P + (size_t)(R0 + tt) * PW + 1024 + hd * 128 + dv)); } }
    const float m0 = ldf(m0g);
    if (wave == 0) {
        const int tt = lane & 7;
        const float lf = ldf(LF + (size_t)(R0 + tt) * 8 + hd), ig = ldf(IG + (size_t)(R0 + tt) * 8 + hd);
        float bb = lf;
#pragma unroll
        for (int o = 1; o < 8; o <<= 1) { const float x = __shfl_up(bb, o, 8); if (tt >= o) bb += x; }
        const float d = ig - bb; float pm = d;
#pragma unroll
        for (int o = 1; o < 8; o <<= 1) { const float x = __shfl_up(pm, o, 8); if (tt >= o) pm = fmaxf(pm, x); }
        if (lane < 8) { const float M = fmaxf(m0, pm); sb[tt] = bb; sd[tt] = d; sM[tt] = M; sg[tt] = fexp(m0 - M); }
    }
    __syncthreads();
    if (tid < 64) { const int t = tid >> 3, s = tid & 7; float a = 0.f;
#pragma unroll 8
        for (int dk = 0; dk < 64; ++dk) a += q[t * 64 + dk] * k[s * 64 + dk];
        S[tid] = (s <= t) ? a * fexp(sd[s] - sM[t]) : 0.f;
    } else if (tid < 128) { const int i = tid - 64, t = i >> 3, part = i & 7; float a = 0.f;
#pragma unroll
        for (int j = 0; j < 8; ++j) a += q[t * 64 + part * 8 + j] * ldf(n0g + part * 8 + j);
        a += __shfl_xor(a, 1); a += __shfl_xor(a, 2); a += __shfl_xor(a, 4);
        if (part == 0) sqn[t] = a;
    }
    { const int s = tid >> 6, dk = tid & 63; skw[tid] = fexp(sd[s] - sM[7]) * k[s * 64 + dk]; }
    __syncthreads();
    if (tid < 8) { float rs = 0.f;
#pragma unroll
        for (int s = 0; s < 8; ++s) rs += S[tid * 8 + s];
        const float den = sg[tid] * sqn[tid] + rs; sdi[tid] = 1.f / fmaxf(fabsf(den), fexp(-(sb[tid] + sM[tid]))); }
    __syncthreads();
    const int dv = tid & 127, tq = tid >> 7;
    float a0 = 0.f, a1 = 0.f;
#pragma unroll 8
    for (int dk = 0; dk < 64; ++dk) { const float c = ldf(C0g + dk * 128 + dv); a0 += q[tq * 64 + dk] * c; a1 += q[(tq + 4) * 64 + dk] * c; }
    float vv[8];
#pragma unroll
    for (int s = 0; s < 8; ++s) vv[s] = v[s * 128 + dv];
    float n0_ = sg[tq] * a0, n1_ = sg[tq + 4] * a1;
#pragma unroll
    for (int s = 0; s < 8; ++s) { n0_ += S[tq * 8 + s] * vv[s]; n1_ += S[(tq + 4) * 8 + s] * vv[s]; }
    const float h0 = n0_ * sdi[tq], h1 = n1_ * sdi[tq + 4];
    const float p0 = wave_sum(h0 * h0), p1 = wave_sum(h1 * h1);
    if (lane == 0) { sss[tq * 2 + (wave & 1)] = p0; sss[(tq + 4) * 2 + (wave & 1)] = p1; }
    __syncthreads();
    { const float r0 = 1.f / sqrtf((sss[tq * 2] + sss[tq * 2 + 1]) * (1.f / 128.f) + 1e-6f), r1 = 1.f / sqrtf((sss[(tq + 4) * 2] + sss[(tq + 4) * 2 + 1]) * (1.f / 128.f) + 1e-6f);
      const float gh = ldf(ghead + hd * 128 + dv);
      const float om0 = bf2f(*(const GAS unsigned short*)(P + (size_t)(R0 + tq) * PW + 2048 + hd * 128 + dv)), om1 = bf2f(*(const GAS unsigned short*)(P + (size_t)(R0 + tq + 4) * PW + 2048 + hd * 128 + dv));
      *(GAS unsigned short*)(CAT + (size_t)(R0 + tq) * DM + hd * 128 + dv) = (unsigned short)f2bf(h0 * r0 * gh * sigmoidf_(om0));
      *(GAS unsigned short*)(CAT + (size_t)(R0 + tq + 4) * DM + hd * 128 + dv) = (unsigned short)f2bf(h1 * r1 * gh * sigmoidf_(om1)); }
    const float gend = sg[7];
#pragma unroll 4
    for (int j = 0; j < 16; ++j) { const int dk = 16 * tq + j; float c = gend * ldf(C0g + dk * 128 + dv);
#pragma unroll
        for (int s = 0; s < 8; ++s) c += skw[s * 64 + dk] * vv[s];
        stf(outC + dk * 128 + dv, c); }
    if (tid < 64) { float n = gend * ldf(n0g + tid);
#pragma unroll
        for (int s = 0; s < 8; ++s) n += skw[s * 64 + tid];
        stf(outN + tid, n); }
    if (tid == 0) stf(outM, sb[7] + sM[7]);
    __syncthreads();
}

DI int sa_slot_idx(int tile, int s) {
    if (tile < 24) { const int sl = tile * 32 + s; return (sl >> 3) * 16 + (sl & 7); }
    if (tile < 40) return 1536 + (tile - 24) * 32 + s;
    return s < 8 ? 2048 + s : -1;
}
DI void sample_attn_unit(const bf16* P, const float* ck, const float* cv, bf16* CAT, int b, int head, LAS unsigned char* lds, unsigned ldsbase, int tid, int wave, int lane0) {
    const int lane = lane0, r31 = lane & 31, h = lane >> 5, R0 = SEQ + 8 * b;
    LAS unsigned char* vtp = lds + wave * (32 * VPITCH); const unsigned vt = ldsbase + (unsigned)wave * (32 * VPITCH);
    LAS float* Ow = (LAS float*)(lds + 73728);
    LAS float* Mw = (LAS float*)(lds + 73728 + 32768);
    LAS float* Lw = Mw + 64;
    bf16x8 Qf[8];
    { const bf16* qp = P + (size_t)(R0 + (r31 & 7)) * PW + 3072 + head * 128 + 8 * h;
#pragma unroll
      for (int ks = 0; ks < 8; ++ks) { u32x4 q = ld16(qp + 16 * ks); if (r31 >= 8) q = (u32x4){0u, 0u, 0u, 0u}; Qf[ks] = __builtin_bit_cast(bf16x8, q); } }
    f32x16 O[4];
#pragma unroll
    for (int d = 0; d < 4; ++d) O[d] = zero16();
    float mrun = -1e30f, lrun = 0.f;
    const float* ckb = ck + (size_t)b * 2048 * 1024 + head * 128; const float* cvb = cv + (size_t)b * 2048 * 1024 + head * 128;
    for (int tile = wave; tile < 41; tile += 8) {
        int lq = lane; asm volatile("" : "+v"(lq));
        const int r31 = lq & 31, h = lq >> 5, lane = lq;
        f32x16 S = zero16();
        if (tile < 40) {
            const float* kp = ckb + (size_t)sa_slot_idx(tile, r31) * 1024 + 8 * h;
#pragma unroll
            for (int ks = 0; ks < 8; ++ks) { const f32x4 a = ld4(kp + 16 * ks), c = ld4(kp + 16 * ks + 4);
                u32x4 w; w.x = pk2(a.x, a.y); w.y = pk2(a.z, a.w); w.z = pk2(c.x, c.y); w.w = pk2(c.z, c.w); S = MFMA32(__builtin_bit_cast(bf16x8, w), Qf[ks], S);
                if (ks == 3) asm volatile("" ::: "memory"); }
            asm volatile("" ::: "memory");
#pragma unroll
            for (int i = 0; i < 16; ++i) { const int id = i * 64 + lane, row = id >> 5, c4 = id & 31; const f32x4 v = ld4(cvb + (size_t)sa_slot_idx(tile, row) * 1024 + 4 * c4);
                u32x2 w; w.x = pk2(v.x, v.y); w.y = pk2(v.z, v.w); *(LAS u32x2*)(vtp + row * VPITCH + c4 * 8) = w;
                if ((i & 7) == 7) asm volatile("" ::: "memory"); }
        } else {
            const bf16* kp = P + (size_t)(R0 + (r31 & 7)) * PW + 4096 + head * 128 + 8 * h;
#pragma unroll
            for (int ks = 0; ks < 8; ++ks) { u32x4 w = ld16(kp + 16 * ks); if (r31 >= 8) w = (u32x4){0u, 0u, 0u, 0u}; S = MFMA32(__builtin_bit_cast(bf16x8, w), Qf[ks], S); }
#pragma unroll
            for (int i = 0; i < 8; ++i) { const int id = i * 64 + lane, row = id >> 4, ch = id & 15; u32x4 w = ld16(P + (size_t)(R0 + (row & 7)) * PW + 5120 + head * 128 + ch * 8); if (row >= 8) w = (u32x4){0u, 0u, 0u, 0u};
                *(LAS u32x4*)(vtp + row * VPITCH + ch * 16) = w; }
        }
        float tmax = -INFINITY;
#pragma unroll
        for (int reg = 0; reg < 16; ++reg) { const int idx = sa_slot_idx(tile, crow(reg, h)); const int dist = 2048 + r31 - idx;
            int mult = 0;
            if (idx >= 0 && r31 < 8 && dist >= 0) mult = (dist <= 128 ? 1 : 0) + (((dist & 3) == 0 && dist <= 512) ? 1 : 0) + (((dist & 15) == 0 && dist <= 2048) ? 1 : 0);
            if (mult) tmax = fmaxf(tmax, S[reg]);
            const float lm = mult == 3 ? 1.5849625f : (mult == 2 ? 1.f : 0.f);
            S[reg] = mult ? S[reg] + lm : -INFINITY; }
        tmax = fmaxf(tmax, __shfl_xor(tmax, 32));
        const float mnew = fmaxf(mrun, tmax), alpha = fexp2(mrun - mnew); mrun = mnew;
        float psum = 0.f;
#pragma unroll
        for (int reg = 0; reg < 16; ++reg) { S[reg] = fexp2(S[reg] - mnew); psum += S[reg]; }
        psum += __shfl_xor(psum, 32);
        lrun = lrun * alpha + psum;
#pragma unroll
        for (int d = 0; d < 4; ++d) O[d] = O[d] * alpha;
        const bf16x8 P0 = pack_step(S, 0), P1 = pack_step(S, 1);
        LDS_WAIT();
#pragma unroll
        for (int d = 0; d < 4; ++d) {
            const bf16x8 A0 = tr_pair(vt, VPITCH, 4 * h, 8 + 4 * h, 32 * d, lane);
            O[d] = MFMA32(A0, P0, O[d]);
            const bf16x8 A1 = tr_pair(vt, VPITCH, 16 + 4 * h, 24 + 4 * h, 32 * d, lane);
            O[d] = MFMA32(A1, P1, O[d]);
        }
    }
    if (r31 < 8) {
#pragma unroll
        for (int d = 0; d < 4; ++d)
#pragma unroll
            for (int reg = 0; reg < 16; ++reg) Ow[(wave * 8 + r31) * 128 + 32 * d + crow(reg, h)] = O[d][reg];
        if (h == 0) { Mw[wave * 8 + r31] = mrun; Lw[wave * 8 + r31] = lrun; }
    }
    __syncthreads();
#pragma unroll
    for (int i = 0; i < 2; ++i) { const int e = tid + 512 * i, t = e >> 7, d = e & 127; float M = -1e30f;
#pragma unroll
        for (int w = 0; w < 8; ++w) M = fmaxf(M, Mw[w * 8 + t]);
        float num = 0.f, den = 0.f;
#pragma unroll
        for (int w = 0; w < 8; ++w) { const float f = fexp2(Mw[w * 8 + t] - M); num += f * Ow[(w * 8 + t) * 128 + d]; den += f * Lw[w * 8 + t]; }
        *(GAS unsigned short*)(CAT + (size_t)(R0 + t) * DM + 1024 + head * 128 + d) = (unsigned short)f2bf(num / den); }
    __syncthreads();
}

DI void sample_attn_unit_v1(const bf16* P, const float* ck, const float* cv, bf16* CAT, int b, int head, LAS unsigned char* lds, int wave, int lane) {
    LAS float* sc = (LAS float*)lds + wave * 136;
    const int t = wave, half = lane >> 5, r31 = lane & 31, R0 = SEQ + 8 * b;
    f32x4 q;
    { const u32x2 w = ld8(P + (size_t)(R0 + t) * PW + 3072 + head * 128 + 4 * r31); q.x = bflo(w.x); q.y = bfhi(w.x); q.z = bflo(w.y); q.w = bfhi(w.y); }
    float Mr = -1e30f, Lr = 0.f; f32x4 Ar = {0.f, 0.f, 0.f, 0.f};
    const float* ckb = ck + (size_t)b * 2048 * 1024 + head * 128 + 4 * r31; const float* cvb = cv + (size_t)b * 2048 * 1024 + head * 128 + 4 * r31;
    for (int br = 0; br < 3; ++br) {
        const int ld = 2 * br;
#pragma unroll 5
        for (int jj = 0; jj < 65; ++jj) { const int j = 2 * jj + half; const bool ok = j <= 128; const int idx = 2048 + t - ((ok ? j : 0) << ld);
            f32x4 kv;
            if (idx >= 2048) { const u32x2 w = ld8(P + (size_t)(R0 + idx - 2048) * PW + 4096 + head * 128 + 4 * r31); kv.x = bflo(w.x); kv.y = bfhi(w.x); kv.z = bflo(w.y); kv.w = bfhi(w.y); }
            else kv = ld4(ckb + (size_t)idx * 1024);
            float s = q.x * kv.x + q.y * kv.y + q.z * kv.z + q.w * kv.w;
            s += __shfl_xor(s, 1); s += __shfl_xor(s, 2); s += __shfl_xor(s, 4); s += __shfl_xor(s, 8); s += __shfl_xor(s, 16);
            if (r31 == 0 && ok) sc[j] = s; }
        LDS_WAIT();
        float s0 = sc[lane], s1 = sc[64 + lane], s2 = (lane == 0) ? sc[128] : -INFINITY;
        const float m = wave_max(fmaxf(s0, fmaxf(s1, s2)));
        s0 = fexp2(s0 - m); s1 = fexp2(s1 - m); s2 = fexp2(s2 - m);
        const float l = wave_sum(s0 + s1 + s2);
        sc[lane] = s0; sc[64 + lane] = s1; if (lane == 0) sc[128] = s2;
        LDS_WAIT();
        f32x4 acc = {0.f, 0.f, 0.f, 0.f};
#pragma unroll 5
        for (int jj = 0; jj < 65; ++jj) { const int j = 2 * jj + half; const bool ok = j <= 128; const int idx = 2048 + t - ((ok ? j : 0) << ld);
            f32x4 vv;
            if (idx >= 2048) { const u32x2 w = ld8(P + (size_t)(R0 + idx - 2048) * PW + 5120 + head * 128 + 4 * r31); vv.x = bflo(w.x); vv.y = bfhi(w.x); vv.z = bflo(w.y); vv.w = bfhi(w.y); }
            else vv = ld4(cvb + (size_t)idx * 1024);
            const float p = ok ? sc[ok ? j : 0] : 0.f;
            acc += vv * p; }
        acc.x += __shfl_xor(acc.x, 32); acc.y += __shfl_xor(acc.y, 32); acc.z += __shfl_xor(acc.z, 32); acc.w += __shfl_xor(acc.w, 32);
        const float Mn = fmaxf(Mr, m), fa = fexp2(Mr - Mn), fb = fexp2(m - Mn);
        Ar = Ar * fa + acc * fb; Lr = Lr * fa + l * fb; Mr = Mn;
        LDS_WAIT();
    }
    if (half == 0) { const float inv = 1.f / Lr; u32x2 w; w.x = pk2(Ar.x * inv, Ar.y * inv); w.y = pk2(Ar.z * inv, Ar.w * inv);
        st8(CAT + (size_t)(R0 + t) * DM + 1024 + head * 128 + 4 * r31, w); }
}

DI f32x4 bf4lo(u32x4 w) { return (f32x4){bflo(w.x), bfhi(w.x), bflo(w.y), bfhi(w.y)}; }
DI f32x4 bf4hi(u32x4 w) { return (f32x4){bflo(w.z), bfhi(w.z), bflo(w.w), bfhi(w.w)}; }
constexpr int CONV_ROWS = 64, CONV_PT = (SEQ / CONV_ROWS) * 704, CONV_TASKS = CONV_PT + 32 * 704;
DI void conv_task(const bf16* GV, bf16* ACT, const float* cw, const float* cb, const float* sconv, int e) {
    int row0, nb, cg; f32x4 gm2[2], gm1[2];
    if (e < CONV_PT) { const int rc = e / 704; cg = e % 704; row0 = rc * CONV_ROWS; nb = CONV_ROWS / 8;
        if (rc == 0) { gm2[0] = gm2[1] = gm1[0] = gm1[1] = (f32x4){0.f, 0.f, 0.f, 0.f}; }
        else { const u32x4 a = ld16(GV + (size_t)(row0 - 2) * NUP + cg * 8), b = ld16(GV + (size_t)(row0 - 1) * NUP + cg * 8);
            gm2[0] = bf4lo(a); gm2[1] = bf4hi(a); gm1[0] = bf4lo(b); gm1[1] = bf4hi(b); }
    } else { const int e2 = e - CONV_PT, bb = e2 / 704; cg = e2 % 704; row0 = SEQ + 8 * bb; nb = 1;
        const float* s0 = sconv + ((size_t)bb * 2) * DFF + cg * 8;
        gm2[0] = ld4(s0); gm2[1] = ld4(s0 + 4); gm1[0] = ld4(s0 + DFF); gm1[1] = ld4(s0 + DFF + 4); }
    const int c0 = cg * 8;
    const f32x4 w0a = ld4(cw + c0), w0b = ld4(cw + c0 + 4), w1a = ld4(cw + DFF + c0), w1b = ld4(cw + DFF + c0 + 4), w2a = ld4(cw + 2 * DFF + c0), w2b = ld4(cw + 2 * DFF + c0 + 4);
    const f32x4 ba = ld4(cb + c0), bb4 = ld4(cb + c0 + 4);
    for (int b8 = 0; b8 < nb; ++b8) {
        u32x4 gw[8], vw[8];
#pragma unroll
        for (int r = 0; r < 8; ++r) { const size_t ro = (size_t)(row0 + 8 * b8 + r) * NUP + c0; gw[r] = ld16(GV + ro); vw[r] = ld16(GV + ro + DFF); }
#pragma unroll
        for (int r = 0; r < 8; ++r) {
            const f32x4 g0 = bf4lo(gw[r]), g1 = bf4hi(gw[r]), v0 = bf4lo(vw[r]), v1 = bf4hi(vw[r]);
            const f32x4 x0 = gm2[0] * w0a + gm1[0] * w1a + g0 * w2a + ba, x1 = gm2[1] * w0b + gm1[1] * w1b + g1 * w2b + bb4;
            u32x4 o; o.x = pk2(siluf_(x0.x) * v0.x, siluf_(x0.y) * v0.y); o.y = pk2(siluf_(x0.z) * v0.z, siluf_(x0.w) * v0.w);
            o.z = pk2(siluf_(x1.x) * v1.x, siluf_(x1.y) * v1.y); o.w = pk2(siluf_(x1.z) * v1.z, siluf_(x1.w) * v1.w);
            st16(ACT + (size_t)(row0 + 8 * b8 + r) * DFF + c0, o);
            gm2[0] = gm1[0]; gm2[1] = gm1[1]; gm1[0] = g0; gm1[1] = g1; }
    }
}

#ifndef MK_SPLIT
#define MK_SPLIT 0
#endif
constexpr int N_PHASES = 22;
struct Args { const float* in[24]; float* out; unsigned char* ws; int ph_lo, ph_hi, li, pad; };

typedef const Args __attribute__((address_space(4)))* KArgs;
struct GOrder {
    pg8::StaticOrder so; int mode, nS, nUnits, G, c; pg8::Unit one;
    DI bool next(int i, pg8::Unit& u) const {
        if (mode == 0) return so.next(i, u);
        if (mode == 1) { const int L = i * G + c; if (L >= nUnits) return false; u.pm = 32; u.pn = L / nS; u.ks = L % nS; return true; }
        if (i) return false; u = one; return true;
    }
    DI void a_ready(const pg8::Unit&) const {}
    DI void done(const pg8::Unit&) const {}
};
DI GOrder order_static(int M, int N, int G, int c) { GOrder o; o.so.init(M, N, G, c); o.mode = 0; o.nS = 1; o.nUnits = 0; o.G = G; o.c = c; o.one = pg8::Unit{0, 0, 0}; return o; }
DI GOrder order_split(int nN, int nS, int G, int c) { GOrder o; o.so.init(256, 256, G, c); o.mode = 1; o.nS = nS; o.nUnits = nN * nS; o.G = G; o.c = c; o.one = pg8::Unit{0, 0, 0}; return o; }
DI GOrder order_one(int pm, int pn) { GOrder o; o.so.init(256, 256, 1, 0); o.mode = 2; o.nS = 1; o.nUnits = 1; o.G = 1; o.c = 0; o.one = pg8::Unit{pm, pn, 0}; return o; }
DI int dequeue(gu32* qw, volatile LAS unsigned* slot, int tid) {
    __syncthreads();
    if (tid == 0) *slot = __hip_atomic_fetch_add(qw, 1u, RLX_AGENT);
    __syncthreads();
    return (int)*slot;
}

__global__ void __launch_bounds__(NTHR, 2) mk_fwd(Args a) {
    extern __shared__ __attribute__((aligned(16))) unsigned char lds_raw[];
    LAS unsigned char* lds = (LAS unsigned char*)lds_raw;
    const unsigned ldsbase = (unsigned)(size_t)lds_raw;
    const int tid = threadIdx.x, lane = tid & 63, wave = __builtin_amdgcn_readfirstlane(tid >> 6);
    const int G = gridDim.x, bid = blockIdx.x;
    volatile LAS unsigned* MISC = (volatile LAS unsigned*)(lds + MISC_OFF);
    for (int u = tid; u < (LDS_BYTES - LDSCTL_OFF) / 4; u += NTHR) ((LAS unsigned*)(lds + LDSCTL_OFF))[u] = 0u;
    __syncthreads();
    unsigned char* const ws = a.ws; float* const out0 = a.out;
    const KArgs ka0 = (KArgs)__builtin_amdgcn_kernarg_segment_ptr();
    XcdBarrier bar = xcd_barrier_post((unsigned*)ws + CW_BAR + a.li * XCD_BAR_WORDS, MISC + 8);
    const int lo = a.ph_lo, hi = a.ph_hi;
#ifndef MK_MASK
#define MK_MASK 0xFFFFFFFFu
#endif
#ifndef MK_DBL
#define MK_DBL 0u
#endif
#ifndef MK_C
#define MK_C 15
#endif
#ifndef MK_DBLC
#define MK_DBLC 0
#endif
#define RPC(j) (((MK_DBLC >> (j)) & 1) ? 2 : 1)
#define RUN(k) (lo <= (k) && (k) < hi)
#define EN(j) ((MK_MASK >> (j)) & 1u)
#define REPS(j) (((MK_DBL >> (j)) & 1u) ? 2 : 1)
#define SEAM(k) do { if (RUN(k) && RUN((k) + 1)) xcd_barrier(bar); } while (0)
#define PH() int ln = lane, td = tid; unsigned char* wsl = ws; float* out = out0; KArgs ka = ka0; asm volatile("" : "+v"(ln), "+v"(td), "+s"(wsl), "+s"(out), "+s"(ka)); \
             const int gw = bid * NWAVES + wave, ngw = G * NWAVES, gt = bid * NTHR + td, ngt = G * NTHR; (void)ln; (void)td; (void)gw; (void)ngw; (void)gt; (void)ngt; (void)out; (void)ka
#define W_(T, off) ((T*)(wsl + (off)))
#define IN_(k) (ka->in[k])
#define QW_(q) ((gu32*)wsl + CW_Q + 64 * (q))
#define PHQ() ln = lane; td = tid; wsl = ws; out = out0; ka = ka0; asm volatile("" : "+v"(ln), "+v"(td), "+s"(wsl), "+s"(out), "+s"(ka))

    if (EN(0) && RUN(0)) for (int rep_ = 0; rep_ < REPS(0); ++rep_) {
        { PH(); p0_mod(IN_(8), IN_(9), IN_(10), IN_(11), W_(float, WS_MOD), lds, bid, G, td, wave, ln); }
        { PH(); p0_rope(W_(float, WS_ROPE), W_(float, WS_ROPE) + 8200 * 64, gt, ngt); }
        { PH(); p0_weights(IN_(12), IN_(15), IN_(18), IN_(21), wsl, lds, gw, ngw, wave, ln); }
        __syncthreads();
    }
    SEAM(0);
    if (EN(1) && RUN(1)) for (int rep_ = 0; rep_ < REPS(1); ++rep_) { PH(); const float* xp = IN_(0); const float* xs = IN_(1);
        load_gate_w(IN_(12), (LAS float*)lds, td); __syncthreads();
        { f32x4 cur[8], nxt[8]; const float* mr = W_(float, WS_MOD);
          row_load(xp + (size_t)(gw < SEQ ? gw : 0) * DM, cur, ln);
          for (int row = gw; row < SEQ; row += ngw) { const int nr = row + ngw; row_load(xp + (size_t)(nr < SEQ ? nr : row) * DM, nxt, ln);
              int lq = ln; asm volatile("" : "+v"(lq));
              modulate_fin(cur, mr, mr + DM, W_(bf16, WS_U) + (size_t)row * DM, (const LAS float*)lds, IN_(13), W_(float, WS_IG), W_(float, WS_LF), row, lq);
#pragma unroll
              for (int j = 0; j < 8; ++j) cur[j] = nxt[j]; }
          for (int row = SEQ + gw; row < MR; row += ngw) { const float* ms = W_(float, WS_MOD) + (size_t)mod_row(row) * NMOD; row_load(xs + (size_t)(row - SEQ) * DM, cur, ln);
              modulate_fin(cur, ms, ms + DM, W_(bf16, WS_U) + (size_t)row * DM, (const LAS float*)lds, IN_(13), W_(float, WS_IG), W_(float, WS_LF), row, ln); } }
        __syncthreads();
    }
    SEAM(1);
    for (int l = 0; l < 2; ++l) {
        const int pb = 2 + 10 * l;
        if (EN(2) && RUN(pb + 0)) for (int rep_ = 0; rep_ < REPS(2); ++rep_) { PH();
            pg8::Gemm g{W_(bf16, WS_U), W_(bf16, WS_WIN) + (size_t)l * NINP * DM, SEQ, NINP, DM, DM}; const GOrder S = order_static(SEQ, NINP, G, bid);
            EpiIn E{wsl, out, l};
            pg8::gemm_phase<EpiIn, GOrder, true, true>(lds, g, S, E);
        }
        SEAM(pb + 0);
        if (EN(3) && RUN(pb + 1)) for (int rep_ = 0; rep_ < REPS(3); ++rep_) { PH();
            for (;;) { const int it = dequeue(QW_(4 * l + 2 * rep_), MISC + 16, td); PHQ();
                if (it < 24) { pg8::Gemm g{W_(bf16, WS_U), W_(bf16, WS_WIN) + (size_t)l * NINP * DM, MR, NINP, DM, DM}; const GOrder S = order_one(32, it); EpiIn E{wsl, out, l};
                    pg8::gemm_phase<EpiIn, GOrder, true, true>(lds, g, S, E); }
                else if (it < 24 + 768) attn_prompt_unit(W_(bf16, WS_P), W_(bf16, WS_OPART), W_(float, WS_ML), it - 24, lds, ldsbase, wave, ln);
                else if (it < 24 + 768 + NUNIT / 2) mlstm_m1_item(W_(bf16, WS_P), W_(float, WS_IG), W_(float, WS_LF), W_(float, WS_SCAL), W_(float, WS_DCT), it - (24 + 768), lds, ldsbase, wave, ln);
                else break; }
            __syncthreads();
        }
        SEAM(pb + 1);
        if (EN(4) && RUN(pb + 2)) for (int rep_ = 0; rep_ < REPS(4); ++rep_) { PH();
            for (;;) { const int it = dequeue(QW_(4 * l + 2 * rep_ + 1), MISC + 16, td); PHQ();
                if (it < 129) { for (int r2 = 0; r2 < RPC(0); ++r2) mlstm_m2(W_(float, WS_SCAL), W_(float, WS_DCT), W_(bf16, WS_CST), W_(float, WS_MST), out + O_CP + (size_t)l * 65536, out + O_NP + (size_t)l * 512, out + O_MP + (size_t)l * 8, it * NTHR + td); }
                else if (it < 129 + 256) { const int u = it - 129, b = u >> 3, hd = u & 7;
#ifdef MK_SA_V1
                    sample_attn_unit_v1(W_(bf16, WS_P), IN_(2) + (size_t)l * 32 * 2048 * 1024, IN_(3) + (size_t)l * 32 * 2048 * 1024, W_(bf16, WS_CAT), b, hd, lds, wave, ln); }
#else
                    for (int r2 = 0; r2 < RPC(1); ++r2) sample_attn_unit(W_(bf16, WS_P), IN_(2) + (size_t)l * 32 * 2048 * 1024, IN_(3) + (size_t)l * 32 * 2048 * 1024, W_(bf16, WS_CAT), b, hd, lds, ldsbase, td, wave, ln); }
#endif
                else if (it < 129 + 512) { const int u = it - (129 + 256), b = u >> 3, hd = u & 7; const size_t so = ((size_t)(l * 32 + b) * 8 + hd);
                    for (int r2 = 0; r2 < RPC(2); ++r2) sample_mlstm_unit(W_(bf16, WS_P), W_(float, WS_IG), W_(float, WS_LF), IN_(4) + so * 8192, IN_(5) + so * 64, IN_(6) + so, IN_(14) + l * 1024, W_(bf16, WS_CAT), out + O_CS + so * 8192, out + O_NS + so * 64, out + O_MS + so, b, hd, lds, td, wave, ln); }
                else if (it < 129 + 512 + 256) { const int ch = it - (129 + 512); for (int r2 = 0; r2 < RPC(3); ++r2) for (int e = ch * 4096 + td; e < (ch + 1) * 4096; e += NTHR) attn_combine(W_(bf16, WS_OPART), W_(float, WS_ML), W_(bf16, WS_CAT), e); }
                else break; }
            __syncthreads();
        }
        SEAM(pb + 2);
        if (EN(5) && RUN(pb + 3)) for (int rep_ = 0; rep_ < REPS(5); ++rep_) { PH(); for (int it = bid; it < NUNIT / 4; it += G) mlstm_m3_item(W_(bf16, WS_P), W_(float, WS_SCAL), W_(bf16, WS_CST), W_(float, WS_MST), IN_(14) + l * 1024, W_(bf16, WS_CAT), it, lds, ldsbase, wave, ln); }
        SEAM(pb + 3);
        if (EN(6) && RUN(pb + 4)) for (int rep_ = 0; rep_ < REPS(6); ++rep_) { PH();
            EpiRes E{W_(float, WS_Y), l == 0 ? IN_(0) : W_(float, WS_XR), W_(float, WS_MOD) + (size_t)l * 33 * NMOD + 2 * DM, W_(float, WS_SLAB)};
#pragma nounroll
            for (int pass = 0; pass < 2; ++pass) {
                pg8::Gemm g{W_(bf16, WS_CAT), W_(bf16, WS_WOUT) + (size_t)l * DM * DM, MR, DM, pass ? 512 : DM, DM};
                const GOrder S = pass ? order_split(8, 4, G, bid) : order_static(SEQ, DM, G, bid);
                pg8::gemm_phase<EpiRes, GOrder, true, true>(lds, g, S, E); }
        }
        SEAM(pb + 4);
        if (EN(7) && RUN(pb + 5)) for (int rep_ = 0; rep_ < REPS(7); ++rep_) { PH(); const float* lg = IN_(16) + l * DM; const float* lb = IN_(17) + l * DM; const float* xs = l == 0 ? IN_(1) : W_(float, WS_XR) + (size_t)SEQ * DM;
            { f32x4 cur[8], nxt[8]; const float* mr = W_(float, WS_MOD) + (size_t)l * 33 * NMOD;
              row_load(W_(float, WS_Y) + (size_t)(gw < SEQ ? gw : 0) * DM, cur, ln);
              for (int row = gw; row < SEQ; row += ngw) { const int nr = row + ngw; row_load(W_(float, WS_Y) + (size_t)(nr < SEQ ? nr : row) * DM, nxt, ln);
                  int lq = ln; asm volatile("" : "+v"(lq));
                  ln_fin(cur, lg, lb, W_(float, WS_XA) + (size_t)row * DM, mr + 3 * DM, mr + 4 * DM, W_(bf16, WS_U) + (size_t)row * DM, (const LAS float*)lds, false, nullptr, nullptr, nullptr, row, lq);
#pragma unroll
                  for (int j = 0; j < 8; ++j) cur[j] = nxt[j]; }
              for (int row = SEQ + gw; row < MR; row += ngw) { const float* ms = W_(float, WS_MOD) + ((size_t)l * 33 + mod_row(row)) * NMOD;
                  slab_row_load(W_(float, WS_SLAB) + (size_t)(row - SEQ) * DM, 4, xs + (size_t)(row - SEQ) * DM, ms + 2 * DM, cur, ln);
                  ln_fin(cur, lg, lb, W_(float, WS_XA) + (size_t)row * DM, ms + 3 * DM, ms + 4 * DM, W_(bf16, WS_U) + (size_t)row * DM, (const LAS float*)lds, false, nullptr, nullptr, nullptr, row, ln); } }
        }
        SEAM(pb + 5);
        if (EN(8) && RUN(pb + 6)) for (int rep_ = 0; rep_ < REPS(8); ++rep_) { PH();
            pg8::Gemm g{W_(bf16, WS_U), W_(bf16, WS_WUP) + (size_t)l * NUP * DM, MR, NUP, DM, DM}; const GOrder S = order_static(MR, NUP, G, bid);
            EpiUp E{W_(bf16, WS_GV), out + O_BP + (size_t)l * 2 * DFF, out + O_BS + (size_t)l * 32 * 2 * DFF};
            pg8::gemm_phase<EpiUp, GOrder, true, true>(lds, g, S, E);
        }
        SEAM(pb + 6);
        if (EN(9) && RUN(pb + 7)) for (int rep_ = 0; rep_ < REPS(9); ++rep_) { PH(); const float* cw = IN_(19) + (size_t)l * 3 * DFF; const float* cb = IN_(20) + (size_t)l * DFF; const float* sc = IN_(7) + (size_t)l * 32 * 2 * DFF;
            for (int e = gt; e < CONV_TASKS; e += ngt) conv_task(W_(bf16, WS_GV), W_(bf16, WS_ACT), cw, cb, sc, e); }
        SEAM(pb + 7);
        if (EN(10) && RUN(pb + 8)) for (int rep_ = 0; rep_ < REPS(10); ++rep_) { PH();
            EpiRes E{W_(float, WS_Y), W_(float, WS_XA), W_(float, WS_MOD) + (size_t)l * 33 * NMOD + 5 * DM, W_(float, WS_SLAB)};
#pragma nounroll
            for (int pass = 0; pass < 2; ++pass) {
                pg8::Gemm g{W_(bf16, WS_ACT), W_(bf16, WS_WDN) + (size_t)l * DM * DFF, MR, DM, pass ? 512 : DFF, DFF};
                const GOrder S = pass ? order_split(8, 11, G, bid) : order_static(SEQ, DM, G, bid);
                pg8::gemm_phase<EpiRes, GOrder, true, true>(lds, g, S, E); }
        }
        SEAM(pb + 8);
        if (EN(11) && RUN(pb + 9)) for (int rep_ = 0; rep_ < REPS(11); ++rep_) { PH(); const float* lg = IN_(22) + l * DM; const float* lb = IN_(23) + l * DM; float* xo = l == 0 ? W_(float, WS_XR) : out + O_XP;
            if (l == 0) { load_gate_w(IN_(12) + (size_t)DM * DIN, (LAS float*)lds, td); __syncthreads(); }
            { f32x4 cur[8]; const float* mr = W_(float, WS_MOD) + (size_t)33 * NMOD;
              bf16* const Ub = l == 0 ? W_(bf16, WS_U) : (bf16*)nullptr;
              for (int row = gw; row < SEQ; row += ngw) { int lq = ln; asm volatile("" : "+v"(lq)); row_load(W_(float, WS_Y) + (size_t)row * DM, cur, lq);
                  ln_fin(cur, lg, lb, xo + (size_t)row * DM, mr, mr + DM, Ub ? Ub + (size_t)row * DM : Ub, (const LAS float*)lds, l == 0, IN_(13) + 16, W_(float, WS_IG), W_(float, WS_LF), row, lq); }
              for (int row = SEQ + gw; row < MR; row += ngw) { const float* ms = W_(float, WS_MOD) + (size_t)(33 + mod_row(row)) * NMOD; const float* ms0 = W_(float, WS_MOD) + ((size_t)l * 33 + mod_row(row)) * NMOD;
                  slab_row_load(W_(float, WS_SLAB) + (size_t)(row - SEQ) * DM, 11, W_(float, WS_XA) + (size_t)row * DM, ms0 + 5 * DM, cur, ln);
                  ln_fin(cur, lg, lb, xo + (size_t)row * DM, ms, ms + DM, Ub ? Ub + (size_t)row * DM : Ub, (const LAS float*)lds, l == 0, IN_(13) + 16, W_(float, WS_IG), W_(float, WS_LF), row, ln); } }
            __syncthreads();
        }
        SEAM(pb + 9);
    }
#undef RUN
#undef SEAM
}

extern "C" void kernel_launch(void* const* d_in, const int* in_sizes, int n_in, void* d_out, int out_size, void* d_ws, size_t ws_size, hipStream_t stream) {
    static int grid = 0;
    if (grid == 0) {
        if (n_in != 24 || out_size != (int)O_END || ws_size < WS_END) { fprintf(stderr, "kernel_launch: unexpected shapes: n_in %d out %d ws %zu (need %zu)\n", n_in, out_size, ws_size, (size_t)WS_END); grid = -1; return; }
        int dev = 0, cus = 0, per_cu = 0;
        if (hipGetDevice(&dev) != hipSuccess || hipDeviceGetAttribute(&cus, hipDeviceAttributeMultiprocessorCount, dev) != hipSuccess) { fprintf(stderr, "kernel_launch: device query failed\n"); grid = -1; return; }
        if (hipFuncSetAttribute((const void*)mk_fwd, hipFuncAttributeMaxDynamicSharedMemorySize, LDS_BYTES) != hipSuccess) { fprintf(stderr, "kernel_launch: hipFuncSetAttribute failed\n"); grid = -1; return; }
        if (hipOccupancyMaxActiveBlocksPerMultiprocessor(&per_cu, (const void*)mk_fwd, NTHR, LDS_BYTES) != hipSuccess || per_cu < 1) fprintf(stderr, "kernel_launch: note: occupancy query reports %d blocks per CU\n", per_cu);
        (void)hipGetLastError();
        grid = cus;
    }
    if (grid < 0) return;
    (void)in_sizes;
    if (hipMemsetAsync((char*)d_ws + WS_CTL, 0, CTL_ZERO_BYTES, stream) != hipSuccess) { fprintf(stderr, "kernel_launch: memset failed\n"); return; }
    Args a{};
    for (int i = 0; i < 24; ++i) a.in[i] = (const float*)d_in[i];
    a.out = (float*)d_out; a.ws = (unsigned char*)d_ws; a.pad = 0;
#if MK_SPLIT
    for (int p = 0; p < N_PHASES; ++p) { a.ph_lo = p; a.ph_hi = p + 1; a.li = p; hipLaunchKernelGGL(mk_fwd, dim3(grid), dim3(NTHR), LDS_BYTES, stream, a); }
#else
    a.ph_lo = 0; a.ph_hi = N_PHASES; a.li = 0;
    hipLaunchKernelGGL(mk_fwd, dim3(grid), dim3(NTHR), LDS_BYTES, stream, a);
#endif
    const hipError_t le = hipPeekAtLastError();
    if (le != hipSuccess) fprintf(stderr, "kernel_launch: launch failed: %s\n", hipGetErrorName(le));
}
```

Measured before the change: 2.864 ms.

## Fuse causal depthwise conv and SiLU gating into up-projection GEMM epilogue

The up-projection GEMM now tiles rows with a 254-row stride and a two-row overlap (reading from a zero-padded U buffer). Its weights are interleaved so each 256-wide tile holds matching gate and value channels. That lets the epilogue compute the causal depthwise conv3, SiLU and gating directly, using DPP lane shifts and LDS for tile-boundary rows, and write ACT without going through the GV intermediate. This removes the separate conv phase, its global barrier and the GV round trip, at the cost of about one percent redundant GEMM rows and a heavier epilogue. The sample attention loop also batches its K/V loads ahead of the MFMA and softmax work and reloads Q per tile, and an optional double-barrier debug macro is added.

```diff
diff --git a/kernel.hip b/kernel.hip
--- a/kernel.hip
+++ b/kernel.hip
@@ -14,7 +14,7 @@
 __host__ __device__ __forceinline__ int perm32(int rho) { const int n = rho >> 4, i = rho & 15; return 8 * (i >> 2) + 4 * n + (i & 3); }
 
 struct Unit { int pm, pn, ks; };
-struct Gemm { const bf16_t* A; const bf16_t* Bt; int M, N, K, ld; };
+struct Gemm { const bf16_t* A; const bf16_t* Bt; int M, N, K, ld, rstepA, roffA; };
 
 struct StaticOrder {
     int nM, nN, nwg, G, c;
@@ -68,7 +68,7 @@
 #pragma unroll
                 for (int n = 0; n < 2; ++n) acc[a][b][m][n] = (f32x4){0.f, 0.f, 0.f, 0.f};
     bf16x8 At[4][2], B0[2][2], B1[2][2];
-    const char* cA = (const char*)g.A + (size_t)cur.pm * tstep + (size_t)cur.ks * K * 2; const char* cB = (const char*)g.Bt + (size_t)cur.pn * tstep + (size_t)cur.ks * K * 2;
+    const char* cA = (const char*)g.A + ((long)cur.pm * g.rstepA + g.roffA) * (long)g.ld * 2 + (size_t)cur.ks * K * 2; const char* cB = (const char*)g.Bt + (size_t)cur.pn * tstep + (size_t)cur.ks * K * 2;
     S.a_ready(cur);
     if constexpr (SP2) {
         PG8_STAGE(PG8_SB(0, 0), cB, voffB); PG8_STAGE(PG8_SB(0, 1), cB + hstep, voffB); PG8_STAGE(PG8_SA(0, 0), cA, voffA); PG8_STAGE(PG8_SA(0, 1), cA + hstep, voffA);
@@ -85,7 +85,7 @@
     }
     for (;;) {
         const bool has_next = S.next(ui + 1, nxt);
-        const char* nA = has_next ? (const char*)g.A + (size_t)nxt.pm * tstep + (size_t)nxt.ks * K * 2 : cA; const char* nB = has_next ? (const char*)g.Bt + (size_t)nxt.pn * tstep + (size_t)nxt.ks * K * 2 : cB;
+        const char* nA = has_next ? (const char*)g.A + ((long)nxt.pm * g.rstepA + g.roffA) * (long)g.ld * 2 + (size_t)nxt.ks * K * 2 : cA; const char* nB = has_next ? (const char*)g.Bt + (size_t)nxt.pn * tstep + (size_t)nxt.ks * K * 2 : cB;
         for (int t = 0; t < nt; t += 2) {
             const bool last = (t == nt - 2);
             const char* a1 = cA + (size_t)(t + 1) * kstep;
@@ -184,8 +184,9 @@
 constexpr size_t WS_WOUT = WS_WIN  + (size_t)2 * NINP * DM * 2;
 constexpr size_t WS_WUP  = WS_WOUT + (size_t)2 * DM * DM * 2;
 constexpr size_t WS_WDN  = WS_WUP  + (size_t)2 * NUP * DM * 2;
-constexpr size_t WS_U    = WS_WDN  + (size_t)2 * DM * DFF * 2;
-constexpr size_t WS_P    = WS_U    + (size_t)MR * DM * 2;
+constexpr size_t WS_UPAD = WS_WDN  + (size_t)2 * DM * DFF * 2;
+constexpr size_t WS_U    = WS_UPAD + (size_t)2 * DM * 2;
+constexpr size_t WS_P    = WS_UPAD + (size_t)(2 + MR + 254) * DM * 2;
 constexpr size_t WS_IG   = WS_P    + (size_t)MR * PW * 2;
 constexpr size_t WS_LF   = WS_IG   + al256((size_t)MR * 8 * 4);
 constexpr size_t WS_SCAL = WS_LF   + al256((size_t)MR * 8 * 4);
@@ -205,7 +206,7 @@
 constexpr int CW_BAR = 4096;
 constexpr int CW_Q = 131072;
 
-constexpr int RING_BYTES = 131072, LDSCTL_OFF = RING_BYTES, MISC_OFF = LDSCTL_OFF + 320, LDS_BYTES = 147456;
+constexpr int RING_BYTES = 131072, LDSCTL_OFF = RING_BYTES, MISC_OFF = LDSCTL_OFF + 320, XB_OFF = LDSCTL_OFF + 1024, LDS_BYTES = 147456;
 
 DI unsigned f2bf(float f) { unsigned u = __builtin_bit_cast(unsigned, f); return (u + 0x7fffu + ((u >> 16) & 1u)) >> 16; }
 DI unsigned pk2(float lo, float hi) { return f2bf(lo) | (f2bf(hi) << 16); }
@@ -288,8 +289,8 @@
         if (r < IT_OUT) { const int kb = r / 64, nb = r % 64;
             transpose_item(w_out + (size_t)l * DM * DM, DM, DM, (bf16*)(ws + WS_WOUT) + (size_t)l * DM * DM, nb * 32, nb * 32, kb * 64, scr, lane); continue; }
         r -= IT_OUT;
-        if (r < IT_UP) { const int kb = r / 352, nb = r % 352;
-            transpose_item(w_up + (size_t)l * DM * NUP, NUP, DM, (bf16*)(ws + WS_WUP) + (size_t)l * NUP * DM, nb * 32, nb * 32, kb * 64, scr, lane); continue; }
+        if (r < IT_UP) { const int kb = r / 352, nb = r % 352, tile = nb >> 3, j0 = 32 * (nb & 7);
+            transpose_item(w_up + (size_t)l * DM * NUP, NUP, DM, (bf16*)(ws + WS_WUP) + (size_t)l * NUP * DM, nb * 32, (j0 >> 7) * DFF + 128 * tile + (j0 & 127), kb * 64, scr, lane); continue; }
         r -= IT_UP;
         { const int kb = r / 64, nb = r % 64;
             transpose_item(w_down + (size_t)l * DFF * DM, DM, DFF, (bf16*)(ws + WS_WDN) + (size_t)l * DM * DFF, nb * 32, nb * 32, kb * 64, scr, lane); }
@@ -472,7 +473,8 @@
 struct EpiIn {
     static constexpr bool PERM = true, AFTER_DRAIN = false;
     unsigned char* wsb; float* outb; int l;
-    DI void operator()(const f32x4 (&acc)[2][2][4][2], const pg8::Unit& u, int wr, int wc, int fr, int fq) const {
+    DI void operator()(const f32x4 (&acc)[2][2][4][2], const pg8::Unit& u, int wr, int wc, int fr0, int fq0) const {
+        int fr = fr0, fq = fq0; asm volatile("" : "+v"(fr), "+v"(fq));
         bf16* P = (bf16*)(wsb + WS_P); const float* cosT = (const float*)(wsb + WS_ROPE); const float* sinT = cosT + 8200 * 64;
         float* kp = outb + O_KP + (size_t)l * 2048 * 1024; float* vp = outb + O_VP + (size_t)l * 2048 * 1024; float* ks = outb + O_KS + (size_t)l * NSMP * 1024; float* vs = outb + O_VS + (size_t)l * NSMP * 1024;
         const int pn = u.pn, rowb = u.pm * 256 + wr * 64 + fr;
@@ -509,7 +511,8 @@
 struct EpiRes {
     static constexpr bool PERM = false, AFTER_DRAIN = false;
     float* Y; const float* resP; const float* gate; float* slab;
-    DI void operator()(const f32x4 (&acc)[2][2][4][2], const pg8::Unit& u, int wr, int wc, int fr, int fq) const {
+    DI void operator()(const f32x4 (&acc)[2][2][4][2], const pg8::Unit& u, int wr, int wc, int fr0, int fq0) const {
+        int fr = fr0, fq = fq0; asm volatile("" : "+v"(fr), "+v"(fq));
         const int rowb = u.pm * 256 + wr * 64 + fr, col0 = u.pn * 256 + wc * 32 + 4 * fq;
         if (u.pm >= 32) {
 #pragma unroll
@@ -535,20 +538,50 @@
                 asm volatile("" ::: "memory"); }
     }
 };
-struct EpiUp {
+DI f32x4 shfl4(f32x4 v, int src) { f32x4 r; r.x = __shfl(v.x, src); r.y = __shfl(v.y, src); r.z = __shfl(v.z, src); r.w = __shfl(v.w, src); return r; }
+template <int CTRL> DI float dpp1(float x) { return __builtin_bit_cast(float, __builtin_amdgcn_update_dpp(0, __builtin_bit_cast(int, x), CTRL, 0xf, 0xf, false)); }
+template <int CTRL> DI f32x4 dpp4(f32x4 v) { f32x4 r; r.x = dpp1<CTRL>(v.x); r.y = dpp1<CTRL>(v.y); r.z = dpp1<CTRL>(v.z); r.w = dpp1<CTRL>(v.w); return r; }
+DI f32x4 sel4(bool c, f32x4 a, f32x4 b) { return c ? a : b; }
+DI f32x4 silu4(f32x4 x) { return (f32x4){siluf_(x.x), siluf_(x.y), siluf_(x.z), siluf_(x.w)}; }
+struct EpiUpConv {
     static constexpr bool PERM = true, AFTER_DRAIN = false;
-    bf16* GV; float* bp; float* bs;
-    DI void operator()(const f32x4 (&acc)[2][2][4][2], const pg8::Unit& u, int wr, int wc, int fr, int fq) const {
-        const int rowb = u.pm * 256 + wr * 64 + fr, colb = u.pn * 256 + wc * 32 + 8 * fq;
+    unsigned char* wsb; float* outb; const float* const __attribute__((address_space(4)))* inp; int l;
+    DI void operator()(const f32x4 (&acc)[2][2][4][2], const pg8::Unit& u, int wr, int wc, int fr0, int fq0) const {
+        int fr = fr0, fq = fq0; asm volatile("" : "+v"(fr), "+v"(fq));
+        bf16* ACT = (bf16*)(wsb + WS_ACT); const float* cw = inp[19] + (size_t)l * 3 * DFF; const float* cb = inp[20] + (size_t)l * DFF; const float* sconv = inp[7] + (size_t)l * 32 * 2 * DFF;
+        float* bp = outb + O_BP + (size_t)l * 2 * DFF; float* bs = outb + O_BS + (size_t)l * 32 * 2 * DFF; LAS float* xb = (LAS float*)(size_t)XB_OFF;
+        const int lane = fq * 16 + fr, chl = wc * 32 + 8 * fq, ch0 = u.pn * 128 + chl, arow = 254 * u.pm - 2;
+#pragma unroll
+        for (int ai = 0; ai < 2; ++ai) if (fr >= 14) { LAS float* p = xb + ((2 * ai + wr) * 2 + (fr - 14)) * 128 + chl; *(LAS f32x4*)p = acc[ai][0][3][0]; *(LAS f32x4*)(p + 4) = acc[ai][0][3][1]; }
+        asm volatile("s_waitcnt lgkmcnt(0)" ::: "memory"); __builtin_amdgcn_s_barrier(); asm volatile("" ::: "memory");
+        const bool smp = arow + 255 >= SEQ;
 #pragma unroll
         for (int ai = 0; ai < 2; ++ai)
 #pragma unroll
-            for (int m = 0; m < 4; ++m) { const int row = rowb + ai * 128 + m * 16; bf16* rp = GV + (size_t)row * NUP + colb;
-                float* o = nullptr;
-                if (u.pn < 22) { if (row < SEQ) { if (row >= SEQ - 2) o = bp + (size_t)(row - (SEQ - 2)) * DFF; } else { const int t = (row - SEQ) & 7; if (t >= 6) o = bs + ((size_t)((row - SEQ) >> 3) * 2 + (t - 6)) * DFF; } }
-#pragma unroll
-                for (int bj = 0; bj < 2; ++bj) { st16(rp + bj * 128, pack8(acc[ai][bj][m][0], acc[ai][bj][m][1]));
-                    if (o) { st4(o + colb + bj * 128, acc[ai][bj][m][0]); st4(o + colb + bj * 128 + 4, acc[ai][bj][m][1]); } } }
+            for (int hb = 0; hb < 2; ++hb) {
+                const int ch = ch0 + 4 * hb;
+                const f32x4 w0 = ld4(cw + ch), w1 = ld4(cw + DFF + ch), w2 = ld4(cw + 2 * DFF + ch), bi = ld4(cb + ch);
+                const int q = 2 * ai + wr;
+                f32x4 p1 = {0.f, 0.f, 0.f, 0.f}, p2 = p1;
+                if (q > 0) { const LAS float* r14 = xb + ((q - 1) * 2) * 128 + chl + 4 * hb; p1 = *(const LAS f32x4*)(r14 + 128); p2 = fr == 0 ? *(const LAS f32x4*)r14 : p1; }
+#pragma unroll
+                for (int m = 0; m < 4; ++m) {
+                    const f32x4 Gv = acc[ai][0][m][hb], Vv = acc[ai][1][m][hb];
+                    const f32x4 c1 = dpp4<0x121>(Gv), c2 = dpp4<0x122>(Gv);
+                    f32x4 g1 = sel4(fr >= 1, c1, p1), g2 = sel4(fr >= 2, c2, p2);
+                    const int rt = 128 * ai + 64 * wr + 16 * m + fr, row = arow + rt;
+                    if (smp && row >= SEQ && row < MR) { const int t = (row - SEQ) & 7;
+                        if (t < 2) { const float* s1 = sconv + ((size_t)((row - SEQ) >> 3) * 2 + 1) * DFF + ch; const f32x4 s1v = ld4(s1);
+                            if (t == 0) { g1 = s1v; g2 = ld4(s1 - DFF); } else g2 = s1v; } }
+                    const f32x4 o = silu4(g2 * w0 + g1 * w1 + Gv * w2 + bi) * Vv;
+                    if (rt >= 2 && row < MR) { u32x2 w; w.x = pg8::cvt_pk_bf16(o.x, o.y); w.y = pg8::cvt_pk_bf16(o.z, o.w); st8(ACT + (size_t)row * DFF + ch, w);
+                        float* op = nullptr;
+                        if (row < SEQ) { if (row >= SEQ - 2) op = bp + (size_t)(row - (SEQ - 2)) * DFF; } else { const int t = (row - SEQ) & 7; if (t >= 6) op = bs + ((size_t)((row - SEQ) >> 3) * 2 + (t - 6)) * DFF; }
+                        if (op) st4(op + ch, Gv); }
+                    p1 = c1; p2 = c2;
+                    asm volatile("" : "+v"(p1), "+v"(p2));
+                }
+            }
     }
 };
 
@@ -859,10 +892,6 @@
     LAS float* Ow = (LAS float*)(lds + 73728);
     LAS float* Mw = (LAS float*)(lds + 73728 + 32768);
     LAS float* Lw = Mw + 64;
-    bf16x8 Qf[8];
-    { const bf16* qp = P + (size_t)(R0 + (r31 & 7)) * PW + 3072 + head * 128 + 8 * h;
-#pragma unroll
-      for (int ks = 0; ks < 8; ++ks) { u32x4 q = ld16(qp + 16 * ks); if (r31 >= 8) q = (u32x4){0u, 0u, 0u, 0u}; Qf[ks] = __builtin_bit_cast(bf16x8, q); } }
     f32x16 O[4];
 #pragma unroll
     for (int d = 0; d < 4; ++d) O[d] = zero16();
@@ -871,18 +900,22 @@
     for (int tile = wave; tile < 41; tile += 8) {
         int lq = lane; asm volatile("" : "+v"(lq));
         const int r31 = lq & 31, h = lq >> 5, lane = lq;
-        f32x16 S = zero16();
+        f32x16 S = zero16(); f32x4 vv[16];
+        bf16x8 Qf[8];
+        { const bf16* qp = P + (size_t)(R0 + (r31 & 7)) * PW + 3072 + head * 128 + 8 * h;
+#pragma unroll
+          for (int ks = 0; ks < 8; ++ks) { u32x4 q = ld16(qp + 16 * ks); if (r31 >= 8) q = (u32x4){0u, 0u, 0u, 0u}; Qf[ks] = __builtin_bit_cast(bf16x8, q); } }
         if (tile < 40) {
             const float* kp = ckb + (size_t)sa_slot_idx(tile, r31) * 1024 + 8 * h;
-#pragma unroll
-            for (int ks = 0; ks < 8; ++ks) { const f32x4 a = ld4(kp + 16 * ks), c = ld4(kp + 16 * ks + 4);
-                u32x4 w; w.x = pk2(a.x, a.y); w.y = pk2(a.z, a.w); w.z = pk2(c.x, c.y); w.w = pk2(c.z, c.w); S = MFMA32(__builtin_bit_cast(bf16x8, w), Qf[ks], S);
-                if (ks == 3) asm volatile("" ::: "memory"); }
+            f32x4 kk[16];
+#pragma unroll
+            for (int ks = 0; ks < 8; ++ks) { kk[2 * ks] = ld4(kp + 16 * ks); kk[2 * ks + 1] = ld4(kp + 16 * ks + 4); }
+#pragma unroll
+            for (int ks = 0; ks < 8; ++ks) { const f32x4 a = kk[2 * ks], c = kk[2 * ks + 1];
+                u32x4 w; w.x = pk2(a.x, a.y); w.y = pk2(a.z, a.w); w.z = pk2(c.x, c.y); w.w = pk2(c.z, c.w); S = MFMA32(__builtin_bit_cast(bf16x8, w), Qf[ks], S); }
             asm volatile("" ::: "memory");
 #pragma unroll
-            for (int i = 0; i < 16; ++i) { const int id = i * 64 + lane, row = id >> 5, c4 = id & 31; const f32x4 v = ld4(cvb + (size_t)sa_slot_idx(tile, row) * 1024 + 4 * c4);
-                u32x2 w; w.x = pk2(v.x, v.y); w.y = pk2(v.z, v.w); *(LAS u32x2*)(vtp + row * VPITCH + c4 * 8) = w;
-                if ((i & 7) == 7) asm volatile("" ::: "memory"); }
+            for (int i = 0; i < 16; ++i) { const int id = i * 64 + lane, row = id >> 5, c4 = id & 31; vv[i] = ld4(cvb + (size_t)sa_slot_idx(tile, row) * 1024 + 4 * c4); }
         } else {
             const bf16* kp = P + (size_t)(R0 + (r31 & 7)) * PW + 4096 + head * 128 + 8 * h;
 #pragma unroll
@@ -890,6 +923,8 @@
 #pragma unroll
             for (int i = 0; i < 8; ++i) { const int id = i * 64 + lane, row = id >> 4, ch = id & 15; u32x4 w = ld16(P + (size_t)(R0 + (row & 7)) * PW + 5120 + head * 128 + ch * 8); if (row >= 8) w = (u32x4){0u, 0u, 0u, 0u};
                 *(LAS u32x4*)(vtp + row * VPITCH + ch * 16) = w; }
+#pragma unroll
+            for (int i = 0; i < 16; ++i) vv[i] = (f32x4){0.f, 0.f, 0.f, 0.f};
         }
         float tmax = -INFINITY;
 #pragma unroll
@@ -909,6 +944,10 @@
 #pragma unroll
         for (int d = 0; d < 4; ++d) O[d] = O[d] * alpha;
         const bf16x8 P0 = pack_step(S, 0), P1 = pack_step(S, 1);
+        if (tile < 40) {
+#pragma unroll
+            for (int i = 0; i < 16; ++i) { const int id = i * 64 + lane, row = id >> 5, c4 = id & 31; u32x2 w; w.x = pk2(vv[i].x, vv[i].y); w.y = pk2(vv[i].z, vv[i].w); *(LAS u32x2*)(vtp + row * VPITCH + c4 * 8) = w; }
+        }
         LDS_WAIT();
 #pragma unroll
         for (int d = 0; d < 4; ++d) {
@@ -1064,7 +1103,10 @@
 #define RUN(k) (lo <= (k) && (k) < hi)
 #define EN(j) ((MK_MASK >> (j)) & 1u)
 #define REPS(j) (((MK_DBL >> (j)) & 1u) ? 2 : 1)
-#define SEAM(k) do { if (RUN(k) && RUN((k) + 1)) xcd_barrier(bar); } while (0)
+#ifndef MK_BAR2
+#define MK_BAR2 0
+#endif
+#define SEAM(k) do { if (RUN(k) && RUN((k) + 1)) { xcd_barrier(bar); if (MK_BAR2) xcd_barrier(bar); } } while (0)
 #define PH() int ln = lane, td = tid; unsigned char* wsl = ws; float* out = out0; KArgs ka = ka0; asm volatile("" : "+v"(ln), "+v"(td), "+s"(wsl), "+s"(out), "+s"(ka)); \
              const int gw = bid * NWAVES + wave, ngw = G * NWAVES, gt = bid * NTHR + td, ngt = G * NTHR; (void)ln; (void)td; (void)gw; (void)ngw; (void)gt; (void)ngt; (void)out; (void)ka
 #define W_(T, off) ((T*)(wsl + (off)))
@@ -1074,7 +1116,8 @@
 
     if (EN(0) && RUN(0)) for (int rep_ = 0; rep_ < REPS(0); ++rep_) {
         { PH(); p0_mod(IN_(8), IN_(9), IN_(10), IN_(11), W_(float, WS_MOD), lds, bid, G, td, wave, ln); }
-        { PH(); p0_rope(W_(float, WS_ROPE), W_(float, WS_ROPE) + 8200 * 64, gt, ngt); }
+        { PH(); p0_rope(W_(float, WS_ROPE), W_(float, WS_ROPE) + 8200 * 64, gt, ngt);
+          if (gt < 2 * DM / 8) st16(W_(bf16, WS_UPAD) + (size_t)gt * 8, (u32x4){0u, 0u, 0u, 0u}); }
         { PH(); p0_weights(IN_(12), IN_(15), IN_(18), IN_(21), wsl, lds, gw, ngw, wave, ln); }
         __syncthreads();
     }
@@ -1096,14 +1139,14 @@
     for (int l = 0; l < 2; ++l) {
         const int pb = 2 + 10 * l;
         if (EN(2) && RUN(pb + 0)) for (int rep_ = 0; rep_ < REPS(2); ++rep_) { PH();
-            pg8::Gemm g{W_(bf16, WS_U), W_(bf16, WS_WIN) + (size_t)l * NINP * DM, SEQ, NINP, DM, DM}; const GOrder S = order_static(SEQ, NINP, G, bid);
+            pg8::Gemm g{W_(bf16, WS_U), W_(bf16, WS_WIN) + (size_t)l * NINP * DM, SEQ, NINP, DM, DM, 256, 0}; const GOrder S = order_static(SEQ, NINP, G, bid);
             EpiIn E{wsl, out, l};
             pg8::gemm_phase<EpiIn, GOrder, true, true>(lds, g, S, E);
         }
         SEAM(pb + 0);
         if (EN(3) && RUN(pb + 1)) for (int rep_ = 0; rep_ < REPS(3); ++rep_) { PH();
             for (;;) { const int it = dequeue(QW_(4 * l + 2 * rep_), MISC + 16, td); PHQ();
-                if (it < 24) { pg8::Gemm g{W_(bf16, WS_U), W_(bf16, WS_WIN) + (size_t)l * NINP * DM, MR, NINP, DM, DM}; const GOrder S = order_one(32, it); EpiIn E{wsl, out, l};
+                if (it < 24) { pg8::Gemm g{W_(bf16, WS_U), W_(bf16, WS_WIN) + (size_t)l * NINP * DM, MR, NINP, DM, DM, 256, 0}; const GOrder S = order_one(32, it); EpiIn E{wsl, out, l};
                     pg8::gemm_phase<EpiIn, GOrder, true, true>(lds, g, S, E); }
                 else if (it < 24 + 768) attn_prompt_unit(W_(bf16, WS_P), W_(bf16, WS_OPART), W_(float, WS_ML), it - 24, lds, ldsbase, wave, ln);
                 else if (it < 24 + 768 + NUNIT / 2) mlstm_m1_item(W_(bf16, WS_P), W_(float, WS_IG), W_(float, WS_LF), W_(float, WS_SCAL), W_(float, WS_DCT), it - (24 + 768), lds, ldsbase, wave, ln);
@@ -1133,7 +1176,7 @@
             EpiRes E{W_(float, WS_Y), l == 0 ? IN_(0) : W_(float, WS_XR), W_(float, WS_MOD) + (size_t)l * 33 * NMOD + 2 * DM, W_(float, WS_SLAB)};
 #pragma nounroll
             for (int pass = 0; pass < 2; ++pass) {
-                pg8::Gemm g{W_(bf16, WS_CAT), W_(bf16, WS_WOUT) + (size_t)l * DM * DM, MR, DM, pass ? 512 : DM, DM};
+                pg8::Gemm g{W_(bf16, WS_CAT), W_(bf16, WS_WOUT) + (size_t)l * DM * DM, MR, DM, pass ? 512 : DM, DM, 256, 0};
                 const GOrder S = pass ? order_split(8, 4, G, bid) : order_static(SEQ, DM, G, bid);
                 pg8::gemm_phase<EpiRes, GOrder, true, true>(lds, g, S, E); }
         }
@@ -1152,19 +1195,16 @@
         }
         SEAM(pb + 5);
         if (EN(8) && RUN(pb + 6)) for (int rep_ = 0; rep_ < REPS(8); ++rep_) { PH();
-            pg8::Gemm g{W_(bf16, WS_U), W_(bf16, WS_WUP) + (size_t)l * NUP * DM, MR, NUP, DM, DM}; const GOrder S = order_static(MR, NUP, G, bid);
-            EpiUp E{W_(bf16, WS_GV), out + O_BP + (size_t)l * 2 * DFF, out + O_BS + (size_t)l * 32 * 2 * DFF};
-            pg8::gemm_phase<EpiUp, GOrder, true, true>(lds, g, S, E);
+            pg8::Gemm g{W_(bf16, WS_U), W_(bf16, WS_WUP) + (size_t)l * NUP * DM, 34 * 256, NUP, DM, DM, 254, -2}; const GOrder S = order_static(34 * 256, NUP, G, bid);
+            EpiUpConv E{wsl, out, ka->in, l};
+            pg8::gemm_phase<EpiUpConv, GOrder, true, true>(lds, g, S, E);
         }
         SEAM(pb + 6);
-        if (EN(9) && RUN(pb + 7)) for (int rep_ = 0; rep_ < REPS(9); ++rep_) { PH(); const float* cw = IN_(19) + (size_t)l * 3 * DFF; const float* cb = IN_(20) + (size_t)l * DFF; const float* sc = IN_(7) + (size_t)l * 32 * 2 * DFF;
-            for (int e = gt; e < CONV_TASKS; e += ngt) conv_task(W_(bf16, WS_GV), W_(bf16, WS_ACT), cw, cb, sc, e); }
-        SEAM(pb + 7);
         if (EN(10) && RUN(pb + 8)) for (int rep_ = 0; rep_ < REPS(10); ++rep_) { PH();
             EpiRes E{W_(float, WS_Y), W_(float, WS_XA), W_(float, WS_MOD) + (size_t)l * 33 * NMOD + 5 * DM, W_(float, WS_SLAB)};
 #pragma nounroll
             for (int pass = 0; pass < 2; ++pass) {
-                pg8::Gemm g{W_(bf16, WS_ACT), W_(bf16, WS_WDN) + (size_t)l * DM * DFF, MR, DM, pass ? 512 : DFF, DFF};
+                pg8::Gemm g{W_(bf16, WS_ACT), W_(bf16, WS_WDN) + (size_t)l * DM * DFF, MR, DM, pass ? 512 : DFF, DFF, 256, 0};
                 const GOrder S = pass ? order_split(8, 11, G, bid) : order_static(SEQ, DM, G, bid);
                 pg8::gemm_phase<EpiRes, GOrder, true, true>(lds, g, S, E); }
         }
```

New measurement: 2.766 ms. 1.04x faster.
